# Optimization experiments

Hardware: AMD Instinct MI355X
Metric: run time of the kernel (lower is better)

## Reference

```python
"""Hybrid diffusion / flow-matching backbone: one inference step over two request groups that share all weights.

Each of the DEPTH layers runs four parallel token mixers on the same adaLN-modulated input, taken from one combined input projection:
  A  2-D neighbourhood attention with a learned relative-position bias,
  B  grouped-query attention with RMS-normalised q/k and 2-D axial rotary positions,
  C  short gated convolution,
  D  multi-scale centred pooling.
Each branch is projected to D_MODEL, the branches are merged by per-channel sigmoid gates, and one output projection follows. Next comes a DeepNorm post-LayerNorm residual, then an expert-choice SwiGLU mixture of experts with a second DeepNorm post-LayerNorm residual.

Context tokens read only context tokens and are modulated by c_ctx. Latent tokens read their latent keys plus all cached context keys in one softmax and are modulated by c.

Inputs:
  x_prompt    (BATCH, SEQ, D_MODEL)          context tokens of new requests (group i)
  x_sample    (DEC_BATCH, DEC_SEQ, D_MODEL)  noisy latent tokens, grid width GRID_W (group ii)
  cache_na_k, cache_na_v    (DEC_BATCH, DEPTH, PAST_LEN, NA_HEADS, HEAD_DIM)
  cache_gqa_k, cache_gqa_v  (DEC_BATCH, DEPTH, PAST_LEN, GQA_KV_HEADS, HEAD_DIM)  (keys RMS-normalised, no position)
  c           (DEC_BATCH, D_MODEL)           conditioning vector of the latent requests
  c_ctx       (D_MODEL,)                     learned modulation vector of context tokens
  weights, each stacked with a leading DEPTH axis.

Returns the tuple
  (y_prompt    (BATCH, SEQ, D_MODEL),
   y_sample    (DEC_BATCH, DEC_SEQ, D_MODEL),
   state_na_k  (BATCH, DEPTH, SEQ, NA_HEADS, HEAD_DIM),
   state_na_v  (BATCH, DEPTH, SEQ, NA_HEADS, HEAD_DIM),
   state_gqa_k (BATCH, DEPTH, SEQ, GQA_KV_HEADS, HEAD_DIM),
   state_gqa_v (BATCH, DEPTH, SEQ, GQA_KV_HEADS, HEAD_DIM))
"""
import functools
import jax, jax.numpy as jnp
from jax import lax
import numpy as np

D_MODEL = 1024
BATCH = 32
SEQ = 256
DEPTH = 4
DEC_BATCH = 8
DEC_SEQ = 2048
PAST_LEN = 512

GRID_W = 64
HEAD_DIM = 64
NA_HEADS = 8
NA_WIN_R = 8
NA_WIN_C = 16
GQA_HEADS = 8
GQA_KV_HEADS = 2
BRANCH_W = 512
N_BRANCH = 4
CONV_K = 3
POOL_WINDOWS = (2, 4, 8, 16)
POOL_GROUPS = 4
POOL_GW = BRANCH_W // POOL_GROUPS
N_EXPERTS = 16
EXPERT_FF = 1024
EC_CAPACITY = 2
Q_BLOCK = 128
ROPE_THETA = 10000.0
LN_EPS = 1e-6
RMS_EPS = 1e-6
N_MOD = 6
ADA_INIT = 0.5
DEEPNORM_ALPHA = (2 * DEPTH) ** 0.25
DEEPNORM_BETA = (8 * DEPTH) ** -0.25
NA_W = NA_HEADS * HEAD_DIM
GQA_QW = GQA_HEADS * HEAD_DIM
GQA_KW = GQA_KV_HEADS * HEAD_DIM
IN_SIZES = (NA_W, NA_W, NA_W, GQA_QW, GQA_KW, GQA_KW, BRANCH_W, BRANCH_W, BRANCH_W, BRANCH_W, N_BRANCH * D_MODEL)
IN_OFFSETS = tuple(int(v) for v in np.cumsum(IN_SIZES)[:-1])
IN_W = int(sum(IN_SIZES))


def layer_norm(x, g, b):
    xf = x.astype(jnp.float32)
    mu = jnp.mean(xf, -1, keepdims=True)
    var = jnp.mean(jnp.square(xf - mu), -1, keepdims=True)
    return ((xf - mu) * lax.rsqrt(var + LN_EPS) * g + b).astype(x.dtype)


def rms_norm(x, g):
    xf = x.astype(jnp.float32)
    return (xf * lax.rsqrt(jnp.mean(xf * xf, -1, keepdims=True) + RMS_EPS) * g).astype(x.dtype)


def adaln(cvec, w, b):
    return jnp.einsum("bd,dk->bk", jax.nn.silu(cvec), w) + b


def modulate(x, shift, scale):
    return x * (1 + scale) + shift


def _rotate(xh, ang):
    x1, x2 = jnp.split(xh.astype(jnp.float32), 2, axis=-1)
    cos = jnp.cos(ang)[None, :, None, :]
    sin = jnp.sin(ang)[None, :, None, :]
    return jnp.concatenate([x1 * cos - x2 * sin, x1 * sin + x2 * cos], -1)


def axial_rope(x):
    """2-D axial rotary: first half of head dims rotate with row t // GRID_W, second half with column t % GRID_W."""
    L = x.shape[1]
    t = jnp.arange(L)
    n_freq = HEAD_DIM // 4
    inv = ROPE_THETA ** (-jnp.arange(n_freq, dtype=jnp.float32) / n_freq)
    ang_r = (t // GRID_W).astype(jnp.float32)[:, None] * inv
    ang_c = (t % GRID_W).astype(jnp.float32)[:, None] * inv
    xr, xc = jnp.split(x, 2, axis=-1)
    return jnp.concatenate([_rotate(xr, ang_r), _rotate(xc, ang_c)], -1).astype(x.dtype)


def blocked_attention(q, k, v):
    """Bidirectional softmax attention, queries in Q_BLOCK blocks.
    q (B, Lq, H, dh); k, v (B, Lk, G, dh) with H = G * R.  Returns (B, Lq, H * dh)."""
    B, Lq, H, dh = q.shape
    G = k.shape[2]
    R = H // G
    scale = dh ** -0.5
    nb = Lq // Q_BLOCK
    qb = q.reshape(B, nb, Q_BLOCK, G, R, dh).transpose(1, 0, 2, 3, 4, 5)

    def one_block(qi):
        s = jnp.einsum("bqgrd,bkgd->bgrqk", qi, k, preferred_element_type=jnp.float32) * scale
        p = jax.nn.softmax(s, axis=-1).astype(v.dtype)
        return jnp.einsum("bgrqk,bkgd->bqgrd", p, v)

    o = lax.map(one_block, qb)
    return o.transpose(1, 0, 2, 3, 4, 5).reshape(B, Lq, H * dh)


def neighbourhood_attention(q, k, v, kc, vc, rpb):
    """Latent 2-D neighbourhood attention plus all context keys in one softmax.
    q, k, v (B, L, H, dh) on a (L // GRID_W, GRID_W) grid; kc, vc (B, P, H, dh) context;
    rpb (H, 2*NA_WIN_R-1, 2*NA_WIN_C-1) bias over 2-D offsets (latent keys only)."""
    B, L, H, dh = q.shape
    rows = L // GRID_W
    wr = min(NA_WIN_R, rows)
    wc = NA_WIN_C
    scale = dh ** -0.5
    qg = q.reshape(B, rows, GRID_W, H, dh).transpose(1, 0, 2, 3, 4)
    kg = k.reshape(B, rows, GRID_W, H, dh)
    vg = v.reshape(B, rows, GRID_W, H, dh)
    cols = np.arange(GRID_W)
    col_start = np.clip(cols - wc // 2, 0, GRID_W - wc)
    col_idx = col_start[:, None] + np.arange(wc)[None, :]
    col_rel = col_idx - cols[:, None] + (NA_WIN_C - 1)
    row_starts = jnp.asarray(np.clip(np.arange(rows) - wr // 2, 0, rows - wr), jnp.int32)
    row_ids = jnp.arange(rows, dtype=jnp.int32)

    def one_row(args):
        qr, r, rs = args
        k_rows = lax.dynamic_slice_in_dim(kg, rs, wr, axis=1)
        v_rows = lax.dynamic_slice_in_dim(vg, rs, wr, axis=1)
        k_win = k_rows[:, :, col_idx]
        v_win = v_rows[:, :, col_idx]
        row_rel = rs + jnp.arange(wr) - r + (NA_WIN_R - 1)
        bias = rpb[:, row_rel[:, None, None], col_rel[None, :, :]]
        s_loc = jnp.einsum("bqhd,biqjhd->bhqij", qr, k_win, preferred_element_type=jnp.float32) * scale
        s_loc = s_loc + bias.transpose(0, 2, 1, 3)[None]
        s_ctx = jnp.einsum("bqhd,bphd->bhqp", qr, kc, preferred_element_type=jnp.float32) * scale
        s = jnp.concatenate([s_loc.reshape(B, H, GRID_W, wr * wc), s_ctx], axis=-1)
        p = jax.nn.softmax(s, axis=-1).astype(v.dtype)
        p_loc = p[..., : wr * wc].reshape(B, H, GRID_W, wr, wc)
        p_ctx = p[..., wr * wc:]
        return (jnp.einsum("bhqij,biqjhd->bqhd", p_loc, v_win)
                + jnp.einsum("bhqp,bphd->bqhd", p_ctx, vc))

    o = lax.map(one_row, (qg, row_ids, row_starts))
    return o.transpose(1, 0, 2, 3, 4).reshape(B, L, H * dh)


def short_conv(xb, xc, xh, w, b):
    """y = B * conv3(C * h), depthwise centred width-3 convolution over positions."""
    u = xc * xh
    y = lax.conv_general_dilated(u, w[:, None, :], window_strides=(1,),
                                 padding=[(CONV_K // 2, CONV_K // 2)],
                                 dimension_numbers=("NWC", "WIO", "NWC"),
                                 feature_group_count=BRANCH_W) + b
    return xb * y


def multiscale_pool(u, w_grp, scale):
    """Four channel groups: centred mean over 2/4/8/16 positions minus the token, per-group linear, per-channel scale."""
    B, L, _ = u.shape
    uf = u.astype(jnp.float32)
    cs = jnp.concatenate([jnp.zeros((B, 1, BRANCH_W), jnp.float32), jnp.cumsum(uf, axis=1)], axis=1)
    t = jnp.arange(L)
    outs = []
    for g, win in enumerate(POOL_WINDOWS):
        lo = jnp.clip(t - win // 2, 0, L)
        hi = jnp.clip(t + win // 2, 0, L)
        sl = slice(g * POOL_GW, (g + 1) * POOL_GW)
        csg = cs[..., sl]
        cnt = (hi - lo).astype(jnp.float32)[None, :, None]
        outs.append((csg[:, hi] - csg[:, lo]) / cnt - uf[..., sl])
    pooled = jnp.stack(outs, axis=2).astype(u.dtype)
    mixed = jnp.einsum("blgc,gcd->blgd", pooled, w_grp)
    return mixed.reshape(B, L, BRANCH_W) * scale


def merge_branches(branches, gate_logits, w_branch, w_out):
    """Project each branch to D_MODEL, merge with per-channel sigmoid gates, then one output projection."""
    B, L, _ = gate_logits.shape
    bstack = jnp.stack(branches, axis=2)
    proj = jnp.einsum("blnc,ncd->blnd", bstack, w_branch)
    gates = jax.nn.sigmoid(gate_logits.reshape(B, L, N_BRANCH, D_MODEL))
    merged = jnp.sum(gates * proj, axis=2)
    return jnp.einsum("bld,de->ble", merged, w_out)


def split_inputs(h, w_in):
    return jnp.split(jnp.einsum("bld,dk->blk", h, w_in), IN_OFFSETS, axis=-1)


def mixer_context(h, p):
    """Context path: every mixer reads context tokens only; no positions."""
    B, L, _ = h.shape
    (na_q, na_k, na_v, g_q, g_k, g_v, cv_b, cv_c, cv_h, pl_u, gate_logits) = split_inputs(h, p["w_in"])
    na_q = na_q.reshape(B, L, NA_HEADS, HEAD_DIM)
    na_k = na_k.reshape(B, L, NA_HEADS, HEAD_DIM)
    na_v = na_v.reshape(B, L, NA_HEADS, HEAD_DIM)
    o_na = blocked_attention(na_q, na_k, na_v)
    g_q = rms_norm(g_q.reshape(B, L, GQA_HEADS, HEAD_DIM), p["qn_g"])
    g_k = rms_norm(g_k.reshape(B, L, GQA_KV_HEADS, HEAD_DIM), p["kn_g"])
    g_v = g_v.reshape(B, L, GQA_KV_HEADS, HEAD_DIM)
    o_gqa = blocked_attention(g_q, g_k, g_v)
    o_conv = short_conv(cv_b, cv_c, cv_h, p["conv_w"], p["conv_b"])
    o_pool = multiscale_pool(pl_u, p["pool_w"], p["pool_scale"])
    y = merge_branches((o_na, o_gqa, o_conv, o_pool), gate_logits, p["w_branch"], p["w_out"])
    return y, (na_k, na_v, g_k, g_v)


def mixer_latent(h, p, na_kc, na_vc, gqa_kc, gqa_vc):
    """Latent path: latent tokens read latent keys (grid positions) plus all cached context keys."""
    B, L, _ = h.shape
    (na_q, na_k, na_v, g_q, g_k, g_v, cv_b, cv_c, cv_h, pl_u, gate_logits) = split_inputs(h, p["w_in"])
    o_na = neighbourhood_attention(na_q.reshape(B, L, NA_HEADS, HEAD_DIM),
                                   na_k.reshape(B, L, NA_HEADS, HEAD_DIM),
                                   na_v.reshape(B, L, NA_HEADS, HEAD_DIM),
                                   na_kc, na_vc, p["na_rpb"])
    g_q = axial_rope(rms_norm(g_q.reshape(B, L, GQA_HEADS, HEAD_DIM), p["qn_g"]))
    g_k = axial_rope(rms_norm(g_k.reshape(B, L, GQA_KV_HEADS, HEAD_DIM), p["kn_g"]))
    g_v = g_v.reshape(B, L, GQA_KV_HEADS, HEAD_DIM)
    o_gqa = blocked_attention(g_q, jnp.concatenate([g_k, gqa_kc], axis=1),
                              jnp.concatenate([g_v, gqa_vc], axis=1))
    o_conv = short_conv(cv_b, cv_c, cv_h, p["conv_w"], p["conv_b"])
    o_pool = multiscale_pool(pl_u, p["pool_w"], p["pool_scale"])
    y = merge_branches((o_na, o_gqa, o_conv, o_pool), gate_logits, p["w_branch"], p["w_out"])
    return y, None


def expert_choice_moe(x, w_router, w_gate, w_up, w_down):
    """Expert-choice routing over all tokens of x as one routed set; each expert takes its top-C tokens."""
    B, L, D = x.shape
    n = B * L
    cap = EC_CAPACITY * n // N_EXPERTS
    xt = x.reshape(n, D)
    aff = jax.nn.softmax(jnp.einsum("nd,de->ne", xt, w_router, preferred_element_type=jnp.float32), axis=-1)
    g, idx = lax.top_k(aff.T, cap)
    xs = xt[idx]
    hdn = jax.nn.silu(jnp.einsum("ecd,edf->ecf", xs, w_gate)) * jnp.einsum("ecd,edf->ecf", xs, w_up)
    ye = jnp.einsum("ecf,efd->ecd", hdn, w_down) * g[..., None].astype(x.dtype)
    y = jnp.zeros_like(xt).at[idx.reshape(-1)].add(ye.reshape(-1, D))
    return y.reshape(B, L, D)


def post_norm_layer(x, mod, mix_fn, p):
    """x <- LN(alpha*x + gate*mixer(mod(x))); x <- LN(alpha*x + gate*moe(mod(x)))."""
    shift1, scale1, gate1, shift2, scale2, gate2 = jnp.split(mod, N_MOD, axis=-1)
    y_mix, ctx = mix_fn(modulate(x, shift1, scale1))
    x = layer_norm(DEEPNORM_ALPHA * x + gate1 * y_mix, p["ln1_g"], p["ln1_b"])
    y_ff = expert_choice_moe(modulate(x, shift2, scale2), p["w_router"], p["w_gate"], p["w_up"], p["w_down"])
    x = layer_norm(DEEPNORM_ALPHA * x + gate2 * y_ff, p["ln2_g"], p["ln2_b"])
    return x, ctx


def setup_inputs(seed: int = 0) -> dict:
    key = jax.random.key(seed)
    ks = jax.random.split(key, 32)
    nrm = lambda k, s: jax.random.normal(k, s, jnp.float32)
    D = D_MODEL
    return {
        "x_prompt": nrm(ks[0], (BATCH, SEQ, D)),
        "x_sample": nrm(ks[1], (DEC_BATCH, DEC_SEQ, D)),
        "cache_na_k": nrm(ks[2], (DEC_BATCH, DEPTH, PAST_LEN, NA_HEADS, HEAD_DIM)),
        "cache_na_v": nrm(ks[3], (DEC_BATCH, DEPTH, PAST_LEN, NA_HEADS, HEAD_DIM)),
        "cache_gqa_k": nrm(ks[4], (DEC_BATCH, DEPTH, PAST_LEN, GQA_KV_HEADS, HEAD_DIM)),
        "cache_gqa_v": nrm(ks[5], (DEC_BATCH, DEPTH, PAST_LEN, GQA_KV_HEADS, HEAD_DIM)),
        "c": nrm(ks[6], (DEC_BATCH, D)),
        "c_ctx": nrm(ks[7], (D,)),
        "w_ada": nrm(ks[8], (DEPTH, D, N_MOD * D)) * (ADA_INIT * D ** -0.5),
        "b_ada": nrm(ks[9], (DEPTH, N_MOD * D)) * 0.01,
        "w_in": nrm(ks[10], (DEPTH, D, IN_W)) * D ** -0.5,
        "na_rpb": nrm(ks[11], (DEPTH, NA_HEADS, 2 * NA_WIN_R - 1, 2 * NA_WIN_C - 1)) * 0.1,
        "qn_g": 1.0 + 0.01 * nrm(ks[12], (DEPTH, HEAD_DIM)),
        "kn_g": 1.0 + 0.01 * nrm(ks[13], (DEPTH, HEAD_DIM)),
        "conv_w": nrm(ks[14], (DEPTH, CONV_K, BRANCH_W)) * CONV_K ** -0.5,
        "conv_b": nrm(ks[15], (DEPTH, BRANCH_W)) * 0.01,
        "pool_w": nrm(ks[16], (DEPTH, POOL_GROUPS, POOL_GW, POOL_GW)) * POOL_GW ** -0.5,
        "pool_scale": 1.0 + 0.01 * nrm(ks[17], (DEPTH, BRANCH_W)),
        "w_branch": nrm(ks[18], (DEPTH, N_BRANCH, BRANCH_W, D)) * BRANCH_W ** -0.5,
        "w_out": nrm(ks[19], (DEPTH, D, D)) * (DEEPNORM_BETA * D ** -0.5),
        "ln1_g": 1.0 + 0.01 * nrm(ks[20], (DEPTH, D)),
        "ln1_b": 0.01 * nrm(ks[21], (DEPTH, D)),
        "ln2_g": 1.0 + 0.01 * nrm(ks[22], (DEPTH, D)),
        "ln2_b": 0.01 * nrm(ks[23], (DEPTH, D)),
        "w_router": nrm(ks[24], (DEPTH, D, N_EXPERTS)) * D ** -0.5,
        "w_gate": nrm(ks[25], (DEPTH, N_EXPERTS, D, EXPERT_FF)) * D ** -0.5,
        "w_up": nrm(ks[26], (DEPTH, N_EXPERTS, D, EXPERT_FF)) * D ** -0.5,
        "w_down": nrm(ks[27], (DEPTH, N_EXPERTS, EXPERT_FF, D)) * (DEEPNORM_BETA * EXPERT_FF ** -0.5),
    }


def reference(x_prompt, x_sample, cache_na_k, cache_na_v, cache_gqa_k, cache_gqa_v, c, c_ctx,
              w_ada, b_ada, w_in, na_rpb, qn_g, kn_g, conv_w, conv_b, pool_w, pool_scale,
              w_branch, w_out, ln1_g, ln1_b, ln2_g, ln2_b, w_router, w_gate, w_up, w_down):
    y_p = x_prompt
    y_s = x_sample
    na_k_list, na_v_list, gqa_k_list, gqa_v_list = [], [], [], []
    for l in range(DEPTH):
        p = {"w_in": w_in[l], "na_rpb": na_rpb[l], "qn_g": qn_g[l], "kn_g": kn_g[l],
             "conv_w": conv_w[l], "conv_b": conv_b[l], "pool_w": pool_w[l], "pool_scale": pool_scale[l],
             "w_branch": w_branch[l], "w_out": w_out[l], "ln1_g": ln1_g[l], "ln1_b": ln1_b[l],
             "ln2_g": ln2_g[l], "ln2_b": ln2_b[l], "w_router": w_router[l], "w_gate": w_gate[l],
             "w_up": w_up[l], "w_down": w_down[l]}
        mod_ctx = adaln(c_ctx[None, :], w_ada[l], b_ada[l])[:, None, :]
        mod_lat = adaln(c, w_ada[l], b_ada[l])[:, None, :]
        y_p, (k_na, v_na, k_g, v_g) = post_norm_layer(y_p, mod_ctx, functools.partial(mixer_context, p=p), p)
        na_k_list.append(k_na)
        na_v_list.append(v_na)
        gqa_k_list.append(k_g)
        gqa_v_list.append(v_g)
        mix_lat = functools.partial(mixer_latent, p=p, na_kc=cache_na_k[:, l], na_vc=cache_na_v[:, l],
                                    gqa_kc=cache_gqa_k[:, l], gqa_vc=cache_gqa_v[:, l])
        y_s, _ = post_norm_layer(y_s, mod_lat, mix_lat, p)
    state_na_k = jnp.stack(na_k_list, axis=1)
    state_na_v = jnp.stack(na_v_list, axis=1)
    state_gqa_k = jnp.stack(gqa_k_list, axis=1)
    state_gqa_v = jnp.stack(gqa_v_list, axis=1)
    return (y_p, y_s, state_na_k, state_na_v, state_gqa_k, state_gqa_v)
```

## Files before the change

kernel.hip:

```cpp
#include <hip/hip_runtime.h>
#include <cstdio>
#include <cstdint>

#ifndef MK_ONE_LAUNCH
#define MK_ONE_LAUNCH 1
#endif

#define LAS __attribute__((address_space(3)))
typedef unsigned short bf16_t;
typedef short bf16x8 __attribute__((ext_vector_type(8)));
typedef float f32x4 __attribute__((ext_vector_type(4)));
typedef float f32x16 __attribute__((ext_vector_type(16)));
typedef unsigned u32x4 __attribute__((ext_vector_type(4)));
typedef unsigned u32x2 __attribute__((ext_vector_type(2)));

constexpr int D = 1024, NCTX = 8192, NLAT = 16384, NTOK = 24576, DEPTH = 4, INW = 8448;
constexpr int C_NAQ = 0, C_NAK = 512, C_NAV = 1024, C_GQ = 1536, C_GK = 2048, C_GV = 2176, C_CVB = 2304, C_CVC = 2816, C_CVH = 3328, C_PLU = 3840, C_GATE = 4352;
constexpr int BRW = 2048;
constexpr float ALPHA = 1.6817928305074290f;
constexpr float LOG2E = 1.4426950408889634f;
constexpr float C2 = 0.125f * 1.4426950408889634f;
constexpr size_t O_X = 0, O_SNAK = (size_t)NTOK * D, O_SNAV = O_SNAK + 16777216, O_SGK = O_SNAV + 16777216, O_SGV = O_SGK + 4194304, O_END = O_SGV + 4194304;
constexpr size_t MiB = 1u << 20;
constexpr size_t WS_CTL = 0, CTL_BYTES = 1 * MiB;
constexpr size_t WS_MOD = 1 * MiB;
constexpr size_t WS_ROPE = 2 * MiB - 16384;
constexpr size_t WS_AFF = 2 * MiB, WS_AFFT = WS_AFF + 1572864, WS_SLOT = WS_AFFT + 1572864, WS_IDX = WS_SLOT + 1572864;
constexpr size_t WS_WI = 8 * MiB, WS_WBR = 74 * MiB, WS_WO = 90 * MiB;
constexpr size_t WS_WGU8 = 98 * MiB, WS_WD8 = 226 * MiB, WS_WI8 = 290 * MiB, WS_H8 = 306 * MiB;
constexpr size_t WS_CNAK = 482 * MiB, WS_CNAV = 498 * MiB, WS_CGK = 514 * MiB, WS_CGV = 518 * MiB;
constexpr size_t WS_H = 522 * MiB, WS_BIG = 570 * MiB, WS_V = WS_BIG, WS_HDN = WS_BIG + 96 * MiB, WS_YE = WS_BIG + 192 * MiB;
constexpr size_t WS_BR = 966 * MiB, WS_MRG = 1062 * MiB, WS_XB = 1110 * MiB, WS_END = 1158 * MiB;
static_assert(WS_IDX + 49152 * 4 <= WS_WI && WS_BIG + (size_t)NTOK * INW * 2 <= WS_BR, "ws map");
constexpr int CW_BAR = 4096;
constexpr int RING_BYTES = 131072, MISC_OFF = RING_BYTES + 320, LDS_BYTES = 147456;

struct Args { const float* in[28]; float* out; unsigned char* ws; int ph_lo, ph_hi; };
enum { I_XP = 0, I_XS, I_CNAK, I_CNAV, I_CGK, I_CGV, I_C, I_CCTX, I_WADA, I_BADA, I_WIN, I_RPB, I_QNG, I_KNG, I_CONVW, I_CONVB, I_POOLW, I_POOLS, I_WBR, I_WOUT, I_LN1G, I_LN1B, I_LN2G, I_LN2B, I_WR, I_WG, I_WU, I_WDN };

#define LDS_WAIT() asm volatile("s_waitcnt lgkmcnt(0)" ::: "memory")
__device__ __forceinline__ unsigned cvt_pk_bf16(float lo, float hi) { unsigned r; asm("v_cvt_pk_bf16_f32 %0, %1, %2" : "=v"(r) : "v"(lo), "v"(hi)); return r; }
typedef _Float16 h16x2 __attribute__((ext_vector_type(2)));
__device__ __forceinline__ unsigned cvt_pk_f16(float lo, float hi) { const h16x2 v = {(_Float16)lo, (_Float16)hi}; return __builtin_bit_cast(unsigned, v); }
__device__ __forceinline__ float h16lo(unsigned w) { return (float)__builtin_bit_cast(h16x2, w)[0]; }
__device__ __forceinline__ float h16hi(unsigned w) { return (float)__builtin_bit_cast(h16x2, w)[1]; }
__device__ __forceinline__ unsigned cvt4_fp8(float a, float b, float c, float d) { int w = 0; w = __builtin_amdgcn_cvt_pk_fp8_f32(a, b, w, false); w = __builtin_amdgcn_cvt_pk_fp8_f32(c, d, w, true); return (unsigned)w; }
constexpr float W8_SCALE = 64.0f;
__device__ __forceinline__ float bflo(unsigned w) { return __uint_as_float(w << 16); }
__device__ __forceinline__ float bfhi(unsigned w) { return __uint_as_float(w & 0xffff0000u); }
__device__ __forceinline__ int opaque_v(int v) { asm volatile("" : "+v"(v)); return v; }
__device__ __forceinline__ int opaque_s(int v) { v = __builtin_amdgcn_readfirstlane(v); asm volatile("" : "+s"(v)); return v; }
__device__ __forceinline__ float wave_sum(float v) {
#pragma unroll
    for (int o = 1; o < 64; o <<= 1) v += __shfl_xor(v, o);
    return v;
}
__device__ __forceinline__ float fast_exp2(float x) { return __builtin_amdgcn_exp2f(x); }
__device__ __forceinline__ float sigmoidf_(float z) { return __builtin_amdgcn_rcpf(1.0f + fast_exp2(-z * LOG2E)); }
__device__ __forceinline__ int modrow_of_tok(int tok) { return tok < NCTX ? 0 : 1 + ((tok - NCTX) >> 11); }

#define XB_TMO      128
#define XB_XCNT(j)  (256  + 64 * (j))
#define XB_XSUB(j)  (1280 + 64 * (j))
#define XB_XGEN(j)  (2304 + 64 * (j))
#define XB_TOP      3328
#define XB_TOPGEN   3392
#define XCD_BAR_WORDS 3456
#define XB_SPIN_CAP (1u << 18)
__device__ __forceinline__ unsigned xb_ld(unsigned* p)              { return __hip_atomic_load(p, __ATOMIC_RELAXED, __HIP_MEMORY_SCOPE_AGENT); }
__device__ __forceinline__ unsigned xb_add(unsigned* p, unsigned v) { return __hip_atomic_fetch_add(p, v, __ATOMIC_RELAXED, __HIP_MEMORY_SCOPE_AGENT); }
__device__ __forceinline__ unsigned xb_xcc_id() { return (unsigned)__builtin_amdgcn_s_getreg((3 << 11) | 20) & 0xFu; }
#define XB_SPIN(cond, bar) do { unsigned _sp = 0; while (cond) { __builtin_amdgcn_s_sleep(1); \
    if ((++_sp & 255u) == 0u) { if (xb_ld(&(bar)[XB_TMO])) break; if (_sp > XB_SPIN_CAP) { atomicAdd(&(bar)[XB_TMO], 1u); break; } } } } while (0)
struct XcdBarrier { unsigned* bar; unsigned x; volatile LAS unsigned* st; };
__device__ __forceinline__ XcdBarrier xcd_barrier_post(unsigned* bar, volatile LAS unsigned* st) {
    XcdBarrier b; b.bar = bar; b.x = xb_xcc_id(); b.st = st;
    if (threadIdx.x == 0) (void)xb_add(&bar[XB_XCNT(b.x)], 1u);
    return b;
}
__device__ __forceinline__ void xcd_barrier_complete(unsigned* bar, unsigned x, unsigned& nloc, unsigned& nx) {
    const unsigned G = gridDim.x * gridDim.y * gridDim.z;
    unsigned sum, cnt, mine, sp = 0u;
    for (;;) {
        sum = 0u; cnt = 0u; mine = 0u;
#pragma unroll
        for (unsigned j = 0; j < 16; ++j) { const unsigned c = xb_ld(&bar[XB_XCNT(j)]); sum += c; cnt += (c > 0u) ? 1u : 0u; mine = (j == x) ? c : mine; }
        if (sum == G) break;
        __builtin_amdgcn_s_sleep(1);
        if ((++sp & 255u) == 0u) { if (xb_ld(&bar[XB_TMO])) break; if (sp > XB_SPIN_CAP) { atomicAdd(&bar[XB_TMO], 1u); break; } }
    }
    nloc = mine > 0u ? mine : 1u; nx = cnt > 0u ? cnt : 1u;
}
__device__ __forceinline__ void xcd_barrier(const XcdBarrier& b) {
    asm volatile("s_waitcnt vmcnt(0)" ::: "memory");
    __syncthreads();
    if (threadIdx.x == 0) {
        unsigned* bar = b.bar;
        __builtin_amdgcn_s_waitcnt(0);
        unsigned nloc = b.st[0], nx = b.st[1];
        if (nloc == 0u) { xcd_barrier_complete(bar, b.x, nloc, nx); b.st[0] = nloc; b.st[1] = nx; }
        const unsigned old = xb_add(&bar[XB_XSUB(b.x)], 1u);
        const unsigned gen = old / nloc;
        if (old + 1u == (gen + 1u) * nloc) {
            __builtin_amdgcn_fence(__ATOMIC_RELEASE, "agent");
            asm volatile("s_waitcnt vmcnt(0)" ::: "memory");
            const unsigned og = xb_add(&bar[XB_TOP], 1u);
            const unsigned tg = og / nx;
            if (og + 1u == (tg + 1u) * nx) xb_add(&bar[XB_TOPGEN], 1u);
            else XB_SPIN(xb_ld(&bar[XB_TOPGEN]) == tg, bar);
            __builtin_amdgcn_fence(__ATOMIC_ACQUIRE, "agent");
            xb_add(&bar[XB_XGEN(b.x)], 1u);
            asm volatile("s_waitcnt vmcnt(0)" ::: "memory");
        } else {
            XB_SPIN(xb_ld(&bar[XB_XGEN(b.x)]) == gen, bar);
            __builtin_amdgcn_fence(__ATOMIC_ACQUIRE, "agent");
            asm volatile("s_waitcnt vmcnt(0)" ::: "memory");
        }
    }
    __syncthreads();
}

namespace pg8 {
constexpr int BM = 256, BK = 64, HALF = 128, HTB = HALF * BK * 2, STAGE_BYTES = 8 * HTB;
__device__ __forceinline__ int lds_byte(int r, int c) { const int st = (r >> 4) * 2 + (c >> 5), rr = r & 15, cc = c & 31, ob = rr * 64 + cc * 2; return st * 1024 + (ob ^ (((ob >> 9) & 1) << 5)); }
__device__ __forceinline__ void stage_rc(int b, int& R, int& C) { const int st = b / 1024, sb = b % 1024, swz = sb ^ (((sb >> 9) & 1) << 5); R = (st >> 1) * 16 + swz / 64; C = (st & 1) * 32 + (swz % 64) / 2; }
__device__ __forceinline__ int perm32(int rho) { const int n = rho >> 4, i = rho & 15; return 8 * (i >> 2) + 4 * n + (i & 3); }
__device__ __forceinline__ int xcd_remap(int L, int nwg) { const int q = nwg >> 3, r = nwg & 7, xcd = L & 7, off = L >> 3; return (xcd < r ? xcd * (q + 1) : r * (q + 1) + (xcd - r) * q) + off; }

struct GUnit { const char* A; const char* B; int pm, pn, aux, rowbase; };

template <class Epi, class Sched>
__device__ __forceinline__ void gemm_phase(LAS unsigned char* lds, const int K, const Sched& S, const Epi& E) {
    const int tid = opaque_v((int)threadIdx.x), wid = __builtin_amdgcn_readfirstlane(tid >> 6), lane = tid & 63, wr = wid >> 2, wc = wid & 3, fr = lane & 15, fq = lane >> 4;
    const int nt = K / BK;
    int sR[2], sC[2]; unsigned voffB[2];
#pragma unroll
    for (int i = 0; i < 2; ++i) { int R, C; stage_rc(tid * 16 + i * 8192, R, C); const int Rb = Epi::PERM ? ((R & ~31) + perm32(R & 31)) : R; sR[i] = R; sC[i] = C; voffB[i] = (unsigned)(Rb * K + C) * 2u; }
    const size_t kstep = (size_t)(BK * 2);
    const size_t hstep = (size_t)HALF * K * 2;
    const unsigned ldsw = (unsigned)wid * 1024u;
    const int aoff = lds_byte(wr * 64 + fr, fq * 8), boff = lds_byte(wc * 32 + fr, fq * 8);
#define PG8_SA(b, h) (((b) * 2 + (h)) * HTB)
#define PG8_SB(b, h) ((4 + (b) * 2 + (h)) * HTB)
#define PG8_STAGE(bufoff, gbase, v0, v1) do { \
        __builtin_amdgcn_global_load_lds((const unsigned*)((const char*)(gbase) + (v0)), (LAS unsigned*)(lds + (bufoff) + ldsw), 16, 0, 0); \
        __builtin_amdgcn_global_load_lds((const unsigned*)((const char*)(gbase) + (v1)), (LAS unsigned*)(lds + (bufoff) + ldsw + 8192), 16, 0, 0); } while (0)
#define PG8_STAGE_B(bufoff, gbase) PG8_STAGE(bufoff, gbase, voffB[0], voffB[1])
#define PG8_LDA(dst, b, h) do { _Pragma("unroll") for (int m = 0; m < 4; ++m) _Pragma("unroll") for (int k = 0; k < 2; ++k) dst[m][k] = *(const LAS bf16x8*)(lds + PG8_SA(b, h) + aoff + m * 2048 + k * 1024); } while (0)
#define PG8_LDB(dst, b, h) do { _Pragma("unroll") for (int n = 0; n < 2; ++n) _Pragma("unroll") for (int k = 0; k < 2; ++k) dst[n][k] = *(const LAS bf16x8*)(lds + PG8_SB(b, h) + boff + n * 2048 + k * 1024); } while (0)
#define PG8_MMA(ai, bj, At, Bt) do { __builtin_amdgcn_s_setprio(1); _Pragma("unroll") for (int m = 0; m < 4; ++m) _Pragma("unroll") for (int n = 0; n < 2; ++n) { \
        if constexpr (Epi::FP8) { typedef int v4i_ __attribute__((ext_vector_type(4))); typedef int v8i_ __attribute__((ext_vector_type(8))); \
            const v8i_ wf = __builtin_shufflevector(__builtin_bit_cast(v4i_, Bt[n][0]), __builtin_bit_cast(v4i_, Bt[n][1]), 0, 1, 2, 3, 4, 5, 6, 7); \
            const v8i_ af = __builtin_shufflevector(__builtin_bit_cast(v4i_, At[m][0]), __builtin_bit_cast(v4i_, At[m][1]), 0, 1, 2, 3, 4, 5, 6, 7); \
            asm volatile("v_mfma_scale_f32_16x16x128_f8f6f4 %0, %1, %2, %0, %3, %4 op_sel_hi:[0,0,0]" : "+v"(acc[ai][bj][m][n]) : "v"(wf), "v"(af), "v"(scl_w), "v"(scl_a)); \
        } else { _Pragma("unroll") for (int k = 0; k < 2; ++k) acc[ai][bj][m][n] = __builtin_amdgcn_mfma_f32_16x16x32_bf16(Bt[n][k], At[m][k], acc[ai][bj][m][n], 0, 0, 0); } } \
        __builtin_amdgcn_s_setprio(0); } while (0)
#define PG8_WAIT_V(n) asm volatile("s_waitcnt vmcnt(" #n ")" ::: "memory")
#define PG8_WAIT_L(n) asm volatile("s_waitcnt lgkmcnt(" #n ")" ::: "memory")
#define PG8_BAR __builtin_amdgcn_s_barrier()
#define PG8_SCHED __builtin_amdgcn_sched_barrier(0)
    GUnit cur, nxt; int ui = 0;
    if (!S.next(0, cur)) return;
    const int scl_w = 0x79797979, scl_a = 0x7f7f7f7f;
    (void)scl_w; (void)scl_a;
    f32x4 acc[2][2][4][2];
#pragma unroll
    for (int a = 0; a < 2; ++a)
#pragma unroll
        for (int b = 0; b < 2; ++b)
#pragma unroll
            for (int m = 0; m < 4; ++m)
#pragma unroll
                for (int n = 0; n < 2; ++n) acc[a][b][m][n] = (f32x4){0.f, 0.f, 0.f, 0.f};
    bf16x8 At[4][2], B0[2][2], B1[2][2];
    unsigned vA00, vA01, vA10, vA11, vN00 = 0, vN01 = 0, vN10 = 0, vN11 = 0;
    vA00 = S.a_off(cur, sR[0], sC[0]); vA01 = S.a_off(cur, sR[1], sC[1]);
    if constexpr (Sched::GATHER) { vA10 = S.a_off(cur, HALF + sR[0], sC[0]); vA11 = S.a_off(cur, HALF + sR[1], sC[1]); } else { vA10 = vA00; vA11 = vA01; }
    const size_t hA = Sched::GATHER ? (size_t)0 : S.a_hstep();
    const char* cA = cur.A; const char* cB = cur.B;
    PG8_STAGE_B(PG8_SB(0, 0), cB); PG8_STAGE_B(PG8_SB(0, 1), cB + hstep); PG8_STAGE(PG8_SA(0, 0), cA, vA00, vA01); PG8_STAGE(PG8_SA(0, 1), cA + hA, vA10, vA11);
    if (wr == 1) PG8_BAR;
    PG8_WAIT_V(2); PG8_BAR;
    PG8_STAGE_B(PG8_SB(1, 0), cB + kstep); PG8_STAGE(PG8_SA(1, 0), cA + kstep, vA00, vA01); PG8_STAGE_B(PG8_SB(1, 1), cB + hstep + kstep);
    PG8_WAIT_V(6); PG8_BAR;
    for (;;) {
        const bool has_next = S.next(ui + 1, nxt);
        const char* nA = has_next ? nxt.A : cA; const char* nB = has_next ? nxt.B : cB;
        if constexpr (Sched::GATHER) { vN00 = vA00; vN01 = vA01; vN10 = vA10; vN11 = vA11;
            if (has_next) { vN00 = S.a_off(nxt, sR[0], sC[0]); vN01 = S.a_off(nxt, sR[1], sC[1]); vN10 = S.a_off(nxt, HALF + sR[0], sC[0]); vN11 = S.a_off(nxt, HALF + sR[1], sC[1]); } }
        for (int t = 0; t < nt; t += 2) {
            const bool last = (t == nt - 2);
            const char* a1 = cA + (size_t)(t + 1) * kstep;
            const char* a2 = last ? nA : cA + (size_t)(t + 2) * kstep; const char* b2 = last ? nB : cB + (size_t)(t + 2) * kstep;
            const char* a3 = a2 + kstep; const char* b3 = b2 + kstep;
            PG8_LDB(B0, 0, 0); PG8_LDB(B1, 0, 1); PG8_SCHED; PG8_LDA(At, 0, 0); PG8_STAGE(PG8_SA(1, 1), a1 + hA, vA10, vA11);
            if constexpr (Sched::GATHER) { if (last) { vA00 = vN00; vA01 = vN01; vA10 = vN10; vA11 = vN11; } }
            PG8_WAIT_V(8); PG8_WAIT_L(0); PG8_BAR; PG8_MMA(0, 0, At, B0); PG8_MMA(0, 1, At, B1); PG8_BAR; PG8_SCHED;
            PG8_LDA(At, 0, 1); PG8_STAGE_B(PG8_SB(0, 0), b2); PG8_STAGE_B(PG8_SB(0, 1), b2 + hstep); PG8_STAGE(PG8_SA(0, 0), a2, vA00, vA01);
            PG8_WAIT_V(8); PG8_WAIT_L(0); PG8_BAR; PG8_MMA(1, 0, At, B0); PG8_MMA(1, 1, At, B1); PG8_BAR; PG8_SCHED;
            PG8_LDB(B0, 1, 0); PG8_LDB(B1, 1, 1); PG8_SCHED; PG8_LDA(At, 1, 0); PG8_STAGE(PG8_SA(0, 1), a2 + hA, vA10, vA11);
            PG8_WAIT_V(8); PG8_WAIT_L(0); PG8_BAR; PG8_MMA(0, 0, At, B0); PG8_MMA(0, 1, At, B1); PG8_BAR; PG8_SCHED;
            PG8_LDA(At, 1, 1); PG8_STAGE_B(PG8_SB(1, 0), b3); PG8_STAGE_B(PG8_SB(1, 1), b3 + hstep); PG8_STAGE(PG8_SA(1, 0), a3, vA00, vA01);
            PG8_WAIT_V(8); PG8_WAIT_L(0); PG8_BAR; PG8_MMA(1, 0, At, B0); PG8_MMA(1, 1, At, B1); PG8_BAR; PG8_SCHED;
        }
        if (wr == 0) PG8_BAR;
        if constexpr (Epi::FP8) asm volatile("s_nop 15\n\ts_nop 15" ::: "memory");
        const bool reset = E(acc, cur, wr, wc, fr, fq);
        if (!has_next) break;
        if (reset) {
#pragma unroll
            for (int a = 0; a < 2; ++a)
#pragma unroll
                for (int b = 0; b < 2; ++b)
#pragma unroll
                    for (int m = 0; m < 4; ++m)
#pragma unroll
                        for (int n = 0; n < 2; ++n) acc[a][b][m][n] = (f32x4){0.f, 0.f, 0.f, 0.f};
        }
        cur = nxt; cA = nA; cB = nB; ++ui;
        if (wr == 1) PG8_BAR;
    }
    PG8_WAIT_V(0);
    PG8_BAR;
#undef PG8_SA
#undef PG8_SB
#undef PG8_STAGE
#undef PG8_STAGE_B
#undef PG8_LDA
#undef PG8_LDB
#undef PG8_MMA
#undef PG8_WAIT_V
#undef PG8_WAIT_L
#undef PG8_BAR
#undef PG8_SCHED
}

struct SchedLin {
    static constexpr bool GATHER = false;
    int G, c, nM, nN, nsub; const char* A; const char* B; int lda, K; size_t asub, bsub;
    __device__ __forceinline__ size_t a_hstep() const { return (size_t)HALF * lda * 2; }
    __device__ __forceinline__ bool next(int i, GUnit& u) const {
        const int j = i / nsub, nb = i - j * nsub; const int L = j * G + c; const int nwg = nM * nN; if (L >= nwg) return false;
        const int wg = xcd_remap(L, nwg), nig = 8 * nN, gid = wg / nig, fm = gid * 8, rem = wg - gid * nig, gsz = (nM - fm) < 8 ? (nM - fm) : 8;
        u.pm = fm + rem % gsz; u.pn = rem / gsz; u.aux = nb; u.rowbase = u.pm * BM;
        u.A = A + (size_t)u.pm * BM * lda * 2 + nb * asub; u.B = B + (size_t)u.pn * BM * K * 2 + nb * bsub; return true;
    }
    __device__ __forceinline__ unsigned a_off(const GUnit&, int row, int col) const { return (unsigned)(row * lda + col) * 2u; }
};
struct SchedGU {
    static constexpr bool GATHER = true;
    int G, c; const char* H; const char* W; const int* idx;
    __device__ __forceinline__ size_t a_hstep() const { return 0; }
    __device__ __forceinline__ bool next(int i, GUnit& u) const {
        const int L = i * G + c; if (L >= 1536) return false;
        const int wg = xcd_remap(L, 1536); int e, pm, pn, lb;
        if (wg < 1024) { e = wg >> 6; const int r = wg & 63; pm = r & 7; pn = r >> 3; lb = 16384 + e * 2048; }
        else { const int w2 = wg - 1024; e = w2 >> 5; const int r = w2 & 31; pm = r & 3; pn = r >> 2; lb = e * 1024; }
        u.pm = pm; u.pn = pn; u.aux = e; u.rowbase = lb + pm * BM; u.A = H; u.B = W + ((size_t)e * 2048 + (size_t)pn * BM) * 1024; return true;
    }
    __device__ __forceinline__ unsigned a_off(const GUnit& u, int row, int col) const { return (unsigned)(idx[u.rowbase + row] * 512 + col) * 2u; }
};
struct SchedDown {
    static constexpr bool GATHER = false;
    int G, c; const char* A; const char* W;
    __device__ __forceinline__ size_t a_hstep() const { return (size_t)HALF * 1024; }
    __device__ __forceinline__ bool next(int i, GUnit& u) const {
        const int L = i * G + c; if (L >= 768) return false;
        const int wg = xcd_remap(L, 768); const int pm = wg >> 2, pn = wg & 3; const int e = pm < 64 ? (pm >> 2) : ((pm - 64) >> 3);
        u.pm = pm; u.pn = pn; u.aux = e; u.rowbase = pm * BM; u.A = A + (size_t)pm * BM * 1024; u.B = W + ((size_t)e * 1024 + (size_t)pn * BM) * 1024; return true;
    }
    __device__ __forceinline__ unsigned a_off(const GUnit&, int row, int col) const { return (unsigned)(row * 512 + col) * 2u; }
};

struct EpiWin {
    static constexpr bool PERM = true, FP8 = false; bf16_t* BIG; float* out; int layer;
    __device__ __forceinline__ bool operator()(f32x4 (&acc)[2][2][4][2], const GUnit& u, int wr, int wc, int fr, int fq) const {
        const int pm = u.pm, pn = u.pn;
#pragma unroll
        for (int bj = 0; bj < 2; ++bj) {
            const int col = pn * BM + bj * HALF + wc * 32 + 8 * fq;
            float* sp = nullptr; int spitch = 0, scol = 0;
            if (pm < 32) {
                if (col >= C_NAK && col < C_NAV) { sp = out + O_SNAK; spitch = 512; scol = col - C_NAK; }
                else if (col >= C_NAV && col < C_GQ) { sp = out + O_SNAV; spitch = 512; scol = col - C_NAV; }
                else if (col >= C_GV && col < C_CVB) { sp = out + O_SGV; spitch = 128; scol = col - C_GV; }
            }
#pragma unroll
            for (int ai = 0; ai < 2; ++ai)
#pragma unroll
                for (int m = 0; m < 4; ++m) {
                    const int t = ai * HALF + wr * 64 + m * 16 + fr; const size_t row = (size_t)pm * BM + t;
                    const f32x4 v0 = acc[ai][bj][m][0], v1 = acc[ai][bj][m][1];
                    u32x4 w; w.x = cvt_pk_bf16(v0[0], v0[1]); w.y = cvt_pk_bf16(v0[2], v0[3]); w.z = cvt_pk_bf16(v1[0], v1[1]); w.w = cvt_pk_bf16(v1[2], v1[3]);
                    *(u32x4*)(BIG + row * INW + col) = w;
                    if (sp) { float* o = sp + ((size_t)(pm * 4 + layer) * 256 + t) * spitch + scol; *(f32x4*)o = v0; *(f32x4*)(o + 4) = v1; }
                }
        }
        return true;
    }
};
struct EpiWinGate {
    static constexpr bool PERM = true, FP8 = true; bf16_t* BIG;
    __device__ __forceinline__ bool operator()(f32x4 (&acc)[2][2][4][2], const GUnit& u, int wr, int wc, int fr, int fq) const {
#pragma unroll
        for (int bj = 0; bj < 2; ++bj) {
            const int col = C_GATE + u.pn * BM + bj * HALF + wc * 32 + 8 * fq;
#pragma unroll
            for (int ai = 0; ai < 2; ++ai)
#pragma unroll
                for (int m = 0; m < 4; ++m) {
                    const size_t row = (size_t)u.pm * BM + ai * HALF + wr * 64 + m * 16 + fr;
                    f32x4 v0 = acc[ai][bj][m][0], v1 = acc[ai][bj][m][1];
#pragma unroll
                    for (int j = 0; j < 4; ++j) { v0[j] = fmaxf(sigmoidf_(v0[j]), 1e-30f); v1[j] = fmaxf(sigmoidf_(v1[j]), 1e-30f); }
                    u32x4 w; w.x = cvt_pk_bf16(v0[0], v0[1]); w.y = cvt_pk_bf16(v0[2], v0[3]); w.z = cvt_pk_bf16(v1[0], v1[1]); w.w = cvt_pk_bf16(v1[2], v1[3]);
                    *(u32x4*)(BIG + row * INW + col) = w;
                }
        }
        return true;
    }
};
struct EpiBranch {
    static constexpr bool PERM = true, FP8 = false; const bf16_t* BIG; bf16_t* MRG;
    __device__ __forceinline__ bool operator()(f32x4 (&acc)[2][2][4][2], const GUnit& u, int wr, int wc, int fr, int fq) const {
        const int nb = u.aux; const bool last = nb == 3; const int dofs = last ? 0 : 1024;
#pragma unroll
        for (int ai = 0; ai < 2; ++ai) {
            const size_t row0 = (size_t)u.pm * BM + ai * HALF + wr * 64 + fr; const int col0 = u.pn * BM + wc * 32 + 8 * fq;
            const bf16_t* gp = BIG + row0 * INW + C_GATE + nb * 1024 + col0;
#pragma unroll
            for (int bj = 0; bj < 2; ++bj) {
                u32x4 g0[4], g1[4];
#pragma unroll
                for (int m = 0; m < 4; ++m) { g0[m] = *(const u32x4*)(gp + (size_t)m * 16 * INW + bj * HALF); g1[m] = *(const u32x4*)(gp + (size_t)m * 16 * INW + bj * HALF + dofs); }
#pragma unroll
                for (int m = 0; m < 4; ++m) {
                    const u32x4 a = g0[m], b = g1[m];
                    float s[8] = {bflo(a.x), bfhi(a.x), bflo(a.y), bfhi(a.y), bflo(a.z), bfhi(a.z), bflo(a.w), bfhi(a.w)};
                    const float d[8] = {bflo(b.x), bfhi(b.x), bflo(b.y), bfhi(b.y), bflo(b.z), bfhi(b.z), bflo(b.w), bfhi(b.w)};
#pragma unroll
                    for (int j = 0; j < 8; ++j) s[j] = last ? s[j] : s[j] * __builtin_amdgcn_rcpf(d[j]);
                    f32x4 v0 = acc[ai][bj][m][0], v1 = acc[ai][bj][m][1];
#pragma unroll
                    for (int j = 0; j < 4; ++j) { v0[j] *= s[j]; v1[j] *= s[4 + j]; }
                    acc[ai][bj][m][0] = v0; acc[ai][bj][m][1] = v1;
                    if (last) { u32x4 w; w.x = cvt_pk_bf16(v0[0], v0[1]); w.y = cvt_pk_bf16(v0[2], v0[3]); w.z = cvt_pk_bf16(v1[0], v1[1]); w.w = cvt_pk_bf16(v1[2], v1[3]);
                        *(u32x4*)(MRG + (row0 + m * 16) * D + col0 + bj * HALF) = w; }
                }
                asm volatile("" ::: "memory");
            }
        }
        return last;
    }
};
struct EpiWout {
    static constexpr bool PERM = true, FP8 = false; const bf16_t* x; const float* mod; bf16_t* V;
    __device__ __forceinline__ bool operator()(f32x4 (&acc)[2][2][4][2], const GUnit& u, int wr, int wc, int fr, int fq) const {
        const int mr = u.pm < 32 ? 0 : 1 + ((u.pm - 32) >> 3); const float* g1 = mod + mr * 6144 + 2048;
#pragma unroll
        for (int bj = 0; bj < 2; ++bj) {
            const int col = u.pn * BM + bj * HALF + wc * 32 + 8 * fq; const f32x4 gv0 = *(const f32x4*)(g1 + col), gv1 = *(const f32x4*)(g1 + col + 4);
            const size_t off0 = ((size_t)u.pm * BM + wr * 64 + fr) * D + col;
#pragma unroll
            for (int ai = 0; ai < 2; ++ai) {
                u32x4 xv[4];
#pragma unroll
                for (int m = 0; m < 4; ++m) xv[m] = *(const u32x4*)(x + off0 + (size_t)(ai * HALF + m * 16) * D);
#pragma unroll
                for (int m = 0; m < 4; ++m) { const u32x4 a = xv[m]; const f32x4 x0 = {h16lo(a.x), h16hi(a.x), h16lo(a.y), h16hi(a.y)}, x1 = {h16lo(a.z), h16hi(a.z), h16lo(a.w), h16hi(a.w)};
                    const f32x4 v0 = ALPHA * x0 + gv0 * acc[ai][bj][m][0], v1 = ALPHA * x1 + gv1 * acc[ai][bj][m][1];
                    u32x4 w; w.x = cvt_pk_f16(v0[0], v0[1]); w.y = cvt_pk_f16(v0[2], v0[3]); w.z = cvt_pk_f16(v1[0], v1[1]); w.w = cvt_pk_f16(v1[2], v1[3]);
                    *(u32x4*)(V + off0 + (size_t)(ai * HALF + m * 16) * D) = w; }
                asm volatile("" ::: "memory");
            }
        }
        return true;
    }
};
struct EpiGU {
    static constexpr bool PERM = true, FP8 = true; unsigned char* HDN8;
    __device__ __forceinline__ bool operator()(f32x4 (&acc)[2][2][4][2], const GUnit& u, int wr, int wc, int fr, int fq) const {
#pragma unroll
        for (int ai = 0; ai < 2; ++ai)
#pragma unroll
            for (int m = 0; m < 4; ++m) { const size_t row = (size_t)u.rowbase + ai * HALF + wr * 64 + m * 16 + fr; float h[8];
#pragma unroll
                for (int n = 0; n < 2; ++n)
#pragma unroll
                    for (int j = 0; j < 4; ++j) { const float g = acc[ai][0][m][n][j], up = acc[ai][1][m][n][j]; h[4 * n + j] = g * sigmoidf_(g) * up; }
                u32x2 w; w.x = cvt4_fp8(h[0], h[1], h[2], h[3]); w.y = cvt4_fp8(h[4], h[5], h[6], h[7]);
                *(u32x2*)(HDN8 + row * 1024 + u.pn * HALF + wc * 32 + 8 * fq) = w; }
        return true;
    }
};
struct EpiDown {
    static constexpr bool PERM = true, FP8 = true; bf16_t* YE;
    __device__ __forceinline__ bool operator()(f32x4 (&acc)[2][2][4][2], const GUnit& u, int wr, int wc, int fr, int fq) const {
#pragma unroll
        for (int ai = 0; ai < 2; ++ai)
#pragma unroll
            for (int m = 0; m < 4; ++m) { const size_t row = (size_t)u.rowbase + ai * HALF + wr * 64 + m * 16 + fr;
#pragma unroll
                for (int bj = 0; bj < 2; ++bj) { const f32x4 v0 = acc[ai][bj][m][0], v1 = acc[ai][bj][m][1];
                    u32x4 w; w.x = cvt_pk_bf16(v0[0], v0[1]); w.y = cvt_pk_bf16(v0[2], v0[3]); w.z = cvt_pk_bf16(v1[0], v1[1]); w.w = cvt_pk_bf16(v1[2], v1[3]);
                    *(u32x4*)(YE + row * 1024 + u.pn * BM + bj * HALF + wc * 32 + 8 * fq) = w; } }
        return true;
    }
};
}

struct AUnit { int opitch; const bf16_t* q; bf16_t* o; const bf16_t* k0; const bf16_t* v0; const bf16_t* k1; const bf16_t* v1; int pitch0, pitch1, nt0, nt1, na, qrow0, krow0; const float* rpb; };
constexpr int KP = 72;
constexpr int VPB = 192;
constexpr int ATT_KBUF = 64 * KP * 2, ATT_VBUF = 64 * VPB, ATT_K = 0, ATT_V = 2 * ATT_KBUF, ATT_RPB = ATT_V + 2 * ATT_VBUF;
typedef short v4i16_t __attribute__((ext_vector_type(4)));
__device__ __forceinline__ u32x2 vtr(const LAS unsigned char* p) { return __builtin_bit_cast(u32x2, __builtin_amdgcn_ds_read_tr16_b64_v4i16((LAS v4i16_t*)p)); }

template <int VAR, bool NA> __device__ __forceinline__ void attn_unit(LAS unsigned char* lds, const AUnit& u) {
    const int tid = opaque_v((int)threadIdx.x), lane = tid & 63, r32 = lane & 31, hh = lane >> 5; const int wid = __builtin_amdgcn_readfirstlane(tid >> 6);
    LAS float* rpbS = (LAS float*)(lds + ATT_RPB);
    bf16x8 qf[4];
    { const bf16_t* qp = u.q + (size_t)(wid * 32 + r32) * INW + hh * 8;
#pragma unroll
      for (int ks = 0; ks < 4; ++ks) qf[ks] = *(const bf16x8*)(qp + ks * 16); }
    if (NA) for (int i = tid; i < 465; i += 512) rpbS[i] = u.rpb[i];
    asm volatile("" :: "v"(qf[0]), "v"(qf[1]), "v"(qf[2]), "v"(qf[3]));
    const int skey = tid >> 3, sch = tid & 7, NT = u.nt0 + u.nt1;
    u32x4 kA, vA, kB, vB;
#define ATT_LOAD(t, KR, VR) do { if (VAR & 4) break; const bf16_t *kp_, *vp_; if ((t) < u.nt0) { const size_t o_ = (size_t)((t) * 64 + skey) * u.pitch0 + sch * 8; kp_ = u.k0 + o_; vp_ = u.v0 + o_; } \
        else { const size_t o_ = (size_t)(((t) - u.nt0) * 64 + skey) * u.pitch1 + sch * 8; kp_ = u.k1 + o_; vp_ = u.v1 + o_; } KR = *(const u32x4*)kp_; VR = *(const u32x4*)vp_; } while (0)
#define ATT_WRITE(b, KR, VR) do { if (VAR & 4) break; *(LAS u32x4*)(lds + ATT_K + (b) * ATT_KBUF + skey * (KP * 2) + sch * 16) = KR; *(LAS u32x4*)(lds + ATT_V + (b) * ATT_VBUF + skey * VPB + sch * 16) = VR; } while (0)
#define ATT_SYNC() do { asm volatile("s_waitcnt lgkmcnt(0)" ::: "memory"); if (!(VAR & 16)) __builtin_amdgcn_s_barrier(); asm volatile("" ::: "memory"); } while (0)
    ATT_LOAD(0, kA, vA); if (NT > 1) ATT_LOAD(1, kB, vB);
    ATT_WRITE(0, kA, vA);
    ATT_SYNC();
    float mrun = -1e30f, lrun = 0.f; f32x16 o0 = {}, o1 = {};
    const int qr = u.qrow0 + (wid >> 1), qc = 32 * (wid & 1) + r32;
    const int rs = min(max(qr - 4, 0), 24), cs = min(max(qc - 8, 0), 48);
    const int vtoff = (4 * hh + ((lane & 15) >> 2)) * VPB + (16 * ((lane >> 4) & 1) + 4 * (lane & 3)) * 2;
#define ATT_COMPUTE(t) do { \
        const bool local = NA && (t) < u.nt0; const int krow = u.krow0 + (t); \
        const bool active = !local || (krow >= rs && krow < rs + 8); \
        if (active) { \
            const LAS unsigned char* Kb = lds + ATT_K + ((t) & 1) * ATT_KBUF; const LAS unsigned char* Vb = lds + ATT_V + ((t) & 1) * ATT_VBUF + vtoff; \
            f32x16 p0 = {}, p1 = {}; \
            _Pragma("unroll") for (int ks = 0; ks < 4; ++ks) { \
                const bf16x8 a0 = *(const LAS bf16x8*)(Kb + r32 * (KP * 2) + (ks * 16 + hh * 8) * 2); \
                const bf16x8 a1 = *(const LAS bf16x8*)(Kb + (32 + r32) * (KP * 2) + (ks * 16 + hh * 8) * 2); \
                if (VAR & 8) { p0[ks] += __builtin_bit_cast(f32x4, a0)[0]; p1[ks] += __builtin_bit_cast(f32x4, a1)[1]; } else { \
                p0 = __builtin_amdgcn_mfma_f32_32x32x16_bf16(a0, qf[ks], p0, 0, 0, 0); \
                p1 = __builtin_amdgcn_mfma_f32_32x32x16_bf16(a1, qf[ks], p1, 0, 0, 0); } } \
            if (!(VAR & 2)) { float rsum; \
              if (local) { \
                const LAS float* br = rpbS + (krow - qr + 7) * 31 + (15 - qc); \
                _Pragma("unroll") for (int i = 0; i < 16; ++i) { const int kc = (i & 3) + 8 * (i >> 2) + 4 * hh; \
                    { const bool ok = kc >= cs && kc < cs + 16; const float b = ok ? br[kc] : 0.f; p0[i] = ok ? p0[i] * C2 + b * LOG2E : -INFINITY; } \
                    { const int kc1 = kc + 32; const bool ok = kc1 >= cs && kc1 < cs + 16; const float b = ok ? br[kc1] : 0.f; p1[i] = ok ? p1[i] * C2 + b * LOG2E : -INFINITY; } } \
                float mt = __builtin_fmaxf(p0[0], p1[0]); \
                _Pragma("unroll") for (int i = 1; i < 16; ++i) mt = __builtin_fmaxf(__builtin_fmaxf(mt, p0[i]), p1[i]); \
                mt = fmaxf(mt, __shfl_xor(mt, 32)); \
                if (__any(mt > mrun + 8.0f)) { const float mn = fmaxf(mrun, mt), al = fast_exp2(mrun - mn); mrun = mn; lrun *= al; \
                    _Pragma("unroll") for (int i = 0; i < 16; ++i) { o0[i] *= al; o1[i] *= al; } } \
                _Pragma("unroll") for (int i = 0; i < 16; ++i) { p0[i] = fast_exp2(p0[i] - mrun); p1[i] = fast_exp2(p1[i] - mrun); } \
              } else { \
                float mt = __builtin_fmaxf(p0[0], p1[0]); \
                _Pragma("unroll") for (int i = 1; i < 16; ++i) mt = __builtin_fmaxf(__builtin_fmaxf(mt, p0[i]), p1[i]); \
                mt = fmaxf(mt, __shfl_xor(mt, 32)) * C2; \
                if (__any(mt > mrun + 8.0f)) {                   \
                    const float mn = fmaxf(mrun, mt), al = fast_exp2(mrun - mn); mrun = mn; lrun *= al; \
                    _Pragma("unroll") for (int i = 0; i < 16; ++i) { o0[i] *= al; o1[i] *= al; } } \
                const float nm = -mrun; \
                _Pragma("unroll") for (int i = 0; i < 16; ++i) { p0[i] = fast_exp2(__builtin_fmaf(p0[i], C2, nm)); p1[i] = fast_exp2(__builtin_fmaf(p1[i], C2, nm)); } \
              } \
              { typedef float f32x2_ __attribute__((ext_vector_type(2))); f32x2_ sa = {p0[0], p0[1]}, sb = {p1[0], p1[1]}; \
                _Pragma("unroll") for (int i = 2; i < 16; i += 2) { sa += (f32x2_){p0[i], p0[i + 1]}; sb += (f32x2_){p1[i], p1[i + 1]}; } \
                sa += sb; rsum = sa[0] + sa[1]; } \
              lrun += rsum; } \
            bf16x8 pf[4]; \
            _Pragma("unroll") for (int s = 0; s < 2; ++s) { \
                u32x4 w; w.x = cvt_pk_bf16(p0[8 * s + 0], p0[8 * s + 1]); w.y = cvt_pk_bf16(p0[8 * s + 2], p0[8 * s + 3]); w.z = cvt_pk_bf16(p0[8 * s + 4], p0[8 * s + 5]); w.w = cvt_pk_bf16(p0[8 * s + 6], p0[8 * s + 7]); \
                pf[s] = __builtin_bit_cast(bf16x8, w); \
                u32x4 x; x.x = cvt_pk_bf16(p1[8 * s + 0], p1[8 * s + 1]); x.y = cvt_pk_bf16(p1[8 * s + 2], p1[8 * s + 3]); x.z = cvt_pk_bf16(p1[8 * s + 4], p1[8 * s + 5]); x.w = cvt_pk_bf16(p1[8 * s + 6], p1[8 * s + 7]); \
                pf[2 + s] = __builtin_bit_cast(bf16x8, x); } \
            _Pragma("unroll") for (int s = 0; s < 4; ++s) { \
                const LAS unsigned char* vp = Vb + 16 * s * VPB; \
                { const u32x2 lo = vtr(vp), hi = vtr(vp + 8 * VPB); const u32x4 w = {lo.x, lo.y, hi.x, hi.y}; \
                  if (VAR & 8) o0[s] += __builtin_bit_cast(f32x4, w)[0] * __builtin_bit_cast(f32x4, pf[s])[1]; else o0 = __builtin_amdgcn_mfma_f32_32x32x16_bf16(__builtin_bit_cast(bf16x8, w), pf[s], o0, 0, 0, 0); } \
                { const u32x2 lo = vtr(vp + 64), hi = vtr(vp + 8 * VPB + 64); const u32x4 w = {lo.x, lo.y, hi.x, hi.y}; \
                  if (VAR & 8) o1[s] += __builtin_bit_cast(f32x4, w)[2] * __builtin_bit_cast(f32x4, pf[s])[3]; else o1 = __builtin_amdgcn_mfma_f32_32x32x16_bf16(__builtin_bit_cast(bf16x8, w), pf[s], o1, 0, 0, 0); } } \
        } } while (0)
    for (int t = 0; t < NT; t += 2) {
        if (t + 2 < NT) ATT_LOAD(t + 2, kA, vA);
        ATT_COMPUTE(t);
        if (t + 1 < NT) ATT_WRITE(1, kB, vB);
        ATT_SYNC();
        if (t + 1 >= NT) break;
        if (t + 3 < NT) ATT_LOAD(t + 3, kB, vB);
        ATT_COMPUTE(t + 1);
        if (t + 2 < NT) ATT_WRITE(0, kA, vA);
        ATT_SYNC();
    }
    const float ltot = lrun + __shfl_xor(lrun, 32), inv = 1.0f / ltot;
    bf16_t* op = u.o + (size_t)(wid * 32 + r32) * u.opitch + 4 * hh;
#pragma unroll
    for (int g = 0; g < 4; ++g) {
        u32x2 w; w.x = cvt_pk_bf16(o0[4 * g] * inv, o0[4 * g + 1] * inv); w.y = cvt_pk_bf16(o0[4 * g + 2] * inv, o0[4 * g + 3] * inv); *(u32x2*)(op + 8 * g) = w;
        u32x2 x; x.x = cvt_pk_bf16(o1[4 * g] * inv, o1[4 * g + 1] * inv); x.y = cvt_pk_bf16(o1[4 * g + 2] * inv, o1[4 * g + 3] * inv); *(u32x2*)(op + 32 + 8 * g) = x;
    }
#undef ATT_LOAD
#undef ATT_WRITE
#undef ATT_SYNC
#undef ATT_COMPUTE
}

template <int VAR> __device__ __forceinline__ void ph_attention(const Args& a, int l, LAS unsigned char* lds, int G, int bx) {
    const bf16_t* BIG = (const bf16_t*)(a.ws + WS_BIG); bf16_t* BR = VAR ? (bf16_t*)(a.ws + WS_H) : (bf16_t*)(a.ws + WS_BR); const int BRW_ = VAR ? 1024 : BRW;
    for (int i = 0;; ++i) {
        const int au = i * G + bx; if (au >= 1536) break;
        AUnit u; u.k1 = nullptr; u.v1 = nullptr; u.pitch1 = 0; u.nt1 = 0; u.na = 0; u.qrow0 = 0; u.krow0 = 0; u.rpb = nullptr; u.pitch0 = INW;
        if (au < 512) {
            const int b = au >> 6, h = (au >> 3) & 7, qb = au & 7; const size_t rq = (size_t)NCTX + b * 2048 + qb * 256, rk = (size_t)NCTX + b * 2048;
            u.q = BIG + rq * INW + C_GQ + h * 64; u.o = BR + rq * BRW_ + 512 + h * 64;
            u.k0 = BIG + rk * INW + C_GK + (h >> 2) * 64; u.v0 = BIG + rk * INW + C_GV + (h >> 2) * 64; u.nt0 = 32;
            const size_t co = (size_t)((b * 4 + l) * 512) * 128 + (h >> 2) * 64;
            u.k1 = (const bf16_t*)(a.ws + WS_CGK) + co; u.v1 = (const bf16_t*)(a.ws + WS_CGV) + co; u.pitch1 = 128; u.nt1 = 8;
        } else if (au < 1024) {
            const int a2 = au - 512, b = a2 >> 6, h = (a2 >> 3) & 7, rq4 = a2 & 7; const size_t rq = (size_t)NCTX + b * 2048 + rq4 * 256;
            u.q = BIG + rq * INW + C_NAQ + h * 64; u.o = BR + rq * BRW_ + h * 64;
            u.qrow0 = 4 * rq4; u.krow0 = min(max(4 * rq4 - 4, 0), 24); const int kend = min(max(4 * rq4 - 1, 0), 24) + 8; u.nt0 = kend - u.krow0;
            const size_t rk = (size_t)NCTX + b * 2048 + u.krow0 * 64;
            u.k0 = BIG + rk * INW + C_NAK + h * 64; u.v0 = BIG + rk * INW + C_NAV + h * 64;
            const size_t co = (size_t)((b * 4 + l) * 512) * 512 + h * 64;
            u.k1 = (const bf16_t*)(a.ws + WS_CNAK) + co; u.v1 = (const bf16_t*)(a.ws + WS_CNAV) + co; u.pitch1 = 512; u.nt1 = 8;
            u.na = 1; u.rpb = a.in[I_RPB] + (size_t)(l * 8 + h) * 465;
        } else {
            const int a3 = au - 1024, kind = a3 >> 8, b = (a3 & 255) >> 3, h = a3 & 7; const size_t rq = (size_t)b * 256;
            if (kind == 0) { u.q = BIG + rq * INW + C_NAQ + h * 64; u.k0 = BIG + rq * INW + C_NAK + h * 64; u.v0 = BIG + rq * INW + C_NAV + h * 64; u.o = BR + rq * BRW_ + h * 64; }
            else { u.q = BIG + rq * INW + C_GQ + h * 64; u.k0 = BIG + rq * INW + C_GK + (h >> 2) * 64; u.v0 = BIG + rq * INW + C_GV + (h >> 2) * 64; u.o = BR + rq * BRW_ + 512 + h * 64; }
            u.nt0 = 4;
        }
        u.opitch = BRW_; if (u.na) attn_unit<VAR, true>(lds, u); else attn_unit<VAR, false>(lds, u);
    }
}

__device__ __forceinline__ void transpose_item(const float* W, int K, int N, void* WT, int mode, LAS float* scr, int item, int lane, bool fp8 = false, int ncols = 0) {
    const int nblk = (ncols ? ncols : N) >> 5, kb = item / nblk, nb = item - kb * nblk, k0 = kb << 6, n0 = nb << 5;
#pragma unroll 8
    for (int i = 0; i < 32; ++i) { const int kk = 2 * i + (lane >> 5); scr[kk * 33 + (lane & 31)] = W[(size_t)(k0 + kk) * N + n0 + (lane & 31)]; }
    LDS_WAIT();
    const int c = lane & 7;
#pragma unroll
    for (int j = 0; j < 4; ++j) { const int n = (lane >> 3) + 8 * j, nn = n0 + n; const int orow = mode == 0 ? nn : (((nn >> 7) << 8) + (nn & 127) + (mode == 2 ? 128 : 0));
        const LAS float* s = scr + (8 * c) * 33 + n;
        if (fp8) { u32x2 o; o.x = cvt4_fp8(s[0 * 33] * W8_SCALE, s[1 * 33] * W8_SCALE, s[2 * 33] * W8_SCALE, s[3 * 33] * W8_SCALE); o.y = cvt4_fp8(s[4 * 33] * W8_SCALE, s[5 * 33] * W8_SCALE, s[6 * 33] * W8_SCALE, s[7 * 33] * W8_SCALE);
            *(u32x2*)((unsigned char*)WT + (size_t)orow * K + k0 + 8 * c) = o; }
        else { u32x4 o; o.x = cvt_pk_bf16(s[0 * 33], s[1 * 33]); o.y = cvt_pk_bf16(s[2 * 33], s[3 * 33]); o.z = cvt_pk_bf16(s[4 * 33], s[5 * 33]); o.w = cvt_pk_bf16(s[6 * 33], s[7 * 33]);
            *(u32x4*)((bf16_t*)WT + (size_t)orow * K + k0 + 8 * c) = o; } }
    LDS_WAIT();
}
constexpr int NI_WINB = 16 * 136, NI_WIN8 = 16 * 128, NI_WIN = NI_WINB + NI_WIN8, NI_BR = 3 * 256, NI_WO = 512, NI_E = 16 * 512, LAYER_ITEMS = NI_WIN + NI_BR + NI_WO + 3 * NI_E;
constexpr int NT_ITEMS = DEPTH * LAYER_ITEMS, NF_ITEMS = 1024, NC_ITEMS = 40960, P0_ITEMS = NT_ITEMS + NF_ITEMS + NC_ITEMS;

__device__ __forceinline__ void ph_prologue(const Args& a, LAS unsigned char* lds, int G, int bx, int tid, int wave, int lane) {
    { const int gt = bx * 512 + tid;
      if (gt < 1024) { const int pos = gt >> 4, f = gt & 15; const double invd = exp10(-(double)f * 0.25);
          const float ang = (float)pos * (float)invd; const double x = (double)ang;
          const double k = rint(x * 0.15915494309189535); const double r = fma(-k, 6.283185307179586, x) - k * 2.4492935982947064e-16;
          const double r2 = r * r; double ts = r, ss = r, tc = 1.0, sc = 1.0;
          for (int q = 1; q <= 14; ++q) { ts *= -r2 / (double)((2 * q) * (2 * q + 1)); ss += ts; tc *= -r2 / (double)((2 * q - 1) * (2 * q)); sc += tc; }
          float* rt = (float*)(a.ws + WS_ROPE); rt[2 * gt] = (float)sc; rt[2 * gt + 1] = (float)ss; } }
    if (bx < 384) {
        LAS float* sil = (LAS float*)lds; LAS float* part = (LAS float*)(lds + 36864);
        for (int i = tid; i < 9 * 1024; i += 512) { const int r = i >> 10, d = i & 1023; const float cv = r == 0 ? a.in[I_CCTX][d] : a.in[I_C][(r - 1) * 1024 + d]; sil[i] = cv * sigmoidf_(cv); }
        __syncthreads();
        for (int it = bx; it < 384; it += G) { const int l = it / 96, cg = it - l * 96;
            float acc[9];
#pragma unroll
            for (int r = 0; r < 9; ++r) acc[r] = 0.f;
            const float* wp = a.in[I_WADA] + ((size_t)l * 1024 + wave * 128) * 6144 + cg * 64 + lane;
#pragma unroll 8
            for (int d = 0; d < 128; ++d) { const float wv = wp[(size_t)d * 6144];
#pragma unroll
                for (int r = 0; r < 9; ++r) acc[r] += sil[r * 1024 + wave * 128 + d] * wv; }
#pragma unroll
            for (int r = 0; r < 9; ++r) part[(wave * 9 + r) * 64 + lane] = acc[r];
            __syncthreads();
            for (int i = tid; i < 576; i += 512) { const int r = i >> 6, col = i & 63; float s = a.in[I_BADA][l * 6144 + cg * 64 + col];
#pragma unroll
                for (int w = 0; w < 8; ++w) s += part[(w * 9 + r) * 64 + col];
                ((float*)(a.ws + WS_MOD))[(size_t)(l * 9 + r) * 6144 + cg * 64 + col] = s; }
            __syncthreads();
        }
    }
    __syncthreads();
    LAS float* scr = (LAS float*)(lds + wave * 16384);
    const int gw = bx * 8 + wave, NGW = G * 8;
    for (int it = gw; it < P0_ITEMS; it += NGW) {
        if (it < NT_ITEMS) {
            const int l = it / LAYER_ITEMS; int r = it - l * LAYER_ITEMS;
            if (r < NI_WINB) { transpose_item(a.in[I_WIN] + (size_t)l * 1024 * INW, 1024, INW, (bf16_t*)(a.ws + WS_WI) + (size_t)l * INW * 1024, 0, scr, r, lane, false, C_GATE); continue; } r -= NI_WINB;
            if (r < NI_WIN8) { transpose_item(a.in[I_WIN] + (size_t)l * 1024 * INW + C_GATE, 1024, INW, a.ws + WS_WI8 + (size_t)l * 4096 * 1024, 0, scr, r, lane, true, 4096); continue; } r -= NI_WIN8;
            if (r < NI_BR) { const int n = r >> 8; transpose_item(a.in[I_WBR] + (size_t)(l * 4 + n) * 512 * 1024, 512, 1024, (bf16_t*)(a.ws + WS_WBR) + (size_t)(l * 4 + n) * 1024 * 512, 0, scr, r & 255, lane); continue; } r -= NI_BR;
            if (r < NI_WO) { transpose_item(a.in[I_WOUT] + (size_t)l * 1024 * 1024, 1024, 1024, (bf16_t*)(a.ws + WS_WO) + (size_t)l * 1024 * 1024, 0, scr, r, lane); continue; } r -= NI_WO;
            const int which = r / NI_E; r -= which * NI_E; const int e = r >> 9; r &= 511; const size_t le = (size_t)(l * 16 + e);
            if (which == 0) transpose_item(a.in[I_WG] + le * 1048576, 1024, 1024, a.ws + WS_WGU8 + le * 2097152, 1, scr, r, lane, true);
            else if (which == 1) transpose_item(a.in[I_WU] + le * 1048576, 1024, 1024, a.ws + WS_WGU8 + le * 2097152, 2, scr, r, lane, true);
            else transpose_item(a.in[I_WDN] + le * 1048576, 1024, 1024, a.ws + WS_WD8 + le * 1048576, 0, scr, r, lane, true);
        } else if (it < NT_ITEMS + NF_ITEMS) {
            const int r = it - NT_ITEMS, l = r >> 8, g = (r >> 6) & 3, cb = (r >> 4) & 3, db = r & 15, c0 = cb * 32, d0 = db * 64;
            const float* pw = a.in[I_POOLW] + ((size_t)(l * 4 + g) * 128 + c0) * 128;
#pragma unroll 8
            for (int q = 0; q < 64; ++q) scr[lane + 64 * q] = pw[lane + 64 * q];
            LDS_WAIT();
            float acc[32];
#pragma unroll
            for (int ci = 0; ci < 32; ++ci) acc[ci] = 0.f;
            const float* wb = a.in[I_WBR] + ((size_t)(l * 4 + 3) * 512 + g * 128) * 1024 + d0 + lane; const float* ps = a.in[I_POOLS] + l * 512 + g * 128;
            for (int j = 0; j < 128; ++j) { const float wv = wb[(size_t)j * 1024] * ps[j];
#pragma unroll
                for (int ci = 0; ci < 32; ++ci) acc[ci] += scr[ci * 128 + j] * wv; }
            bf16_t* o = (bf16_t*)(a.ws + WS_WBR) + ((size_t)(l * 4 + 3) * 1024 + d0 + lane) * 512 + g * 128 + c0;
#pragma unroll
            for (int q = 0; q < 4; ++q) { u32x4 w; w.x = cvt_pk_bf16(acc[8 * q], acc[8 * q + 1]); w.y = cvt_pk_bf16(acc[8 * q + 2], acc[8 * q + 3]); w.z = cvt_pk_bf16(acc[8 * q + 4], acc[8 * q + 5]); w.w = cvt_pk_bf16(acc[8 * q + 6], acc[8 * q + 7]);
                *(u32x4*)(o + 8 * q) = w; }
            LDS_WAIT();
        } else {
            int r = it - NT_ITEMS - NF_ITEMS; const float* src; bf16_t* dst;
            if (r < 16384) { src = a.in[I_CNAK]; dst = (bf16_t*)(a.ws + WS_CNAK); }
            else if (r < 32768) { r -= 16384; src = a.in[I_CNAV]; dst = (bf16_t*)(a.ws + WS_CNAV); }
            else if (r < 36864) { r -= 32768; src = a.in[I_CGK]; dst = (bf16_t*)(a.ws + WS_CGK); }
            else { r -= 36864; src = a.in[I_CGV]; dst = (bf16_t*)(a.ws + WS_CGV); }
            const size_t e0 = (size_t)r * 512 + lane * 8; const f32x4 x0 = *(const f32x4*)(src + e0), x1 = *(const f32x4*)(src + e0 + 4);
            u32x4 w; w.x = cvt_pk_bf16(x0[0], x0[1]); w.y = cvt_pk_bf16(x0[2], x0[3]); w.z = cvt_pk_bf16(x1[0], x1[1]); w.w = cvt_pk_bf16(x1[2], x1[3]);
            *(u32x4*)(dst + e0) = w;
        }
    }
}

__device__ __forceinline__ float sum16(float v) { v += __shfl_xor(v, 1); v += __shfl_xor(v, 2); v += __shfl_xor(v, 4); v += __shfl_xor(v, 8); return v; }
__device__ __forceinline__ float sum32(float v) { v = sum16(v); v += __shfl_xor(v, 16); return v; }
__device__ __forceinline__ void ph_x(const Args& a, int l, int gw, int NGW, int lane) {
    const float* mod = (const float*)(a.ws + WS_MOD); bf16_t* H = (bf16_t*)(a.ws + WS_H);
    const int* slot = (const int*)(a.ws + WS_SLOT); const float* aff = (const float*)(a.ws + WS_AFF); const bf16_t* YE = (const bf16_t*)(a.ws + WS_YE);
    const int s = lane & 31, r = lane >> 5;
    for (int t0 = gw * 2; t0 < NTOK; t0 += NGW * 2) {
        const int tok = t0 + r, mr = modrow_of_tok(tok); float* xo = a.out + (size_t)tok * D + 8 * s; bf16_t* xb = (bf16_t*)(a.ws + WS_XB) + (size_t)tok * D + 8 * s; f32x4 x[8];
        if (l == 0) { const float* xi = (tok < NCTX ? a.in[I_XP] + (size_t)tok * D : a.in[I_XS] + (size_t)(tok - NCTX) * D) + 8 * s;
#pragma unroll
            for (int c = 0; c < 4; ++c) { x[2 * c] = *(const f32x4*)(xi + 256 * c); x[2 * c + 1] = *(const f32x4*)(xi + 256 * c + 4); }
        } else {
#pragma unroll
            for (int c = 0; c < 4; ++c) { const u32x4 w = *(const u32x4*)(xb + 256 * c); x[2 * c] = (f32x4){h16lo(w.x), h16hi(w.x), h16lo(w.y), h16hi(w.y)}; x[2 * c + 1] = (f32x4){h16lo(w.z), h16hi(w.z), h16lo(w.w), h16hi(w.w)}; }
            f32x4 acc[8];
#pragma unroll
            for (int j = 0; j < 8; ++j) acc[j] = (f32x4){0.f, 0.f, 0.f, 0.f};
            int sl = -1; float af = 0.f; if (s < 16) { sl = slot[(size_t)s * NTOK + tok]; af = aff[tok * 16 + s]; }
            unsigned m = (unsigned)(__ballot(sl >= 0) >> (32 * r)) & 0xffffu;
            const int ebase = tok < NCTX ? 0 : 16384, ecap = tok < NCTX ? 1024 : 2048;
            while (__any(m != 0u)) {
                const bool valid = m != 0u; const int e = valid ? __builtin_ctz(m) : 0; m &= m - 1u;
                const int si = __shfl(sl, (lane & 32) + e); const float g = valid ? __shfl(af, (lane & 32) + e) : 0.f;
                const bf16_t* yr = YE + (size_t)(ebase + e * ecap + (valid ? si : 0)) * D + 8 * s;
#pragma unroll
                for (int c = 0; c < 4; ++c) { const u32x4 w = *(const u32x4*)(yr + 256 * c);
                    acc[2 * c][0] += g * bflo(w.x); acc[2 * c][1] += g * bfhi(w.x); acc[2 * c][2] += g * bflo(w.y); acc[2 * c][3] += g * bfhi(w.y);
                    acc[2 * c + 1][0] += g * bflo(w.z); acc[2 * c + 1][1] += g * bfhi(w.z); acc[2 * c + 1][2] += g * bflo(w.w); acc[2 * c + 1][3] += g * bfhi(w.w); }
            }
            const float* mp = mod + (size_t)((l - 1) * 9 + mr) * 6144 + 5 * 1024 + 8 * s; float s1 = 0.f;
#pragma unroll
            for (int c = 0; c < 4; ++c)
#pragma unroll
                for (int h = 0; h < 2; ++h) { const int j = 2 * c + h; const f32x4 g2 = *(const f32x4*)(mp + 256 * c + 4 * h); x[j] = ALPHA * x[j] + g2 * acc[j]; s1 += (x[j][0] + x[j][1]) + (x[j][2] + x[j][3]); }
            const float mean = sum32(s1) * (1.f / D); float s2 = 0.f;
#pragma unroll
            for (int j = 0; j < 8; ++j) { x[j] = x[j] - mean; s2 += (x[j][0] * x[j][0] + x[j][1] * x[j][1]) + (x[j][2] * x[j][2] + x[j][3] * x[j][3]); }
            const float rstd = 1.0f / sqrtf(sum32(s2) * (1.f / D) + 1e-6f);
            const float* gp = a.in[I_LN2G] + (l - 1) * 1024 + 8 * s; const float* bp = a.in[I_LN2B] + (l - 1) * 1024 + 8 * s;
#pragma unroll
            for (int c = 0; c < 4; ++c)
#pragma unroll
                for (int h = 0; h < 2; ++h) { const int j = 2 * c + h; x[j] = x[j] * rstd * *(const f32x4*)(gp + 256 * c + 4 * h) + *(const f32x4*)(bp + 256 * c + 4 * h); }
        }
        if (l == DEPTH) {
#pragma unroll
            for (int c = 0; c < 4; ++c) { *(f32x4*)(xo + 256 * c) = x[2 * c]; *(f32x4*)(xo + 256 * c + 4) = x[2 * c + 1]; } }
        else {
#pragma unroll
            for (int c = 0; c < 4; ++c) { u32x4 w; w.x = cvt_pk_f16(x[2 * c][0], x[2 * c][1]); w.y = cvt_pk_f16(x[2 * c][2], x[2 * c][3]); w.z = cvt_pk_f16(x[2 * c + 1][0], x[2 * c + 1][1]); w.w = cvt_pk_f16(x[2 * c + 1][2], x[2 * c + 1][3]); *(u32x4*)(xb + 256 * c) = w; } }
        if (l < DEPTH) { const float* mp = mod + (size_t)(l * 9 + mr) * 6144 + 8 * s; bf16_t* ho = H + (size_t)tok * D + 8 * s; unsigned char* ho8 = a.ws + WS_H8 + (size_t)tok * D + 8 * s;
#pragma unroll
            for (int c = 0; c < 4; ++c) { f32x4 h0, h1;
                { const f32x4 sh = *(const f32x4*)(mp + 256 * c), sc = *(const f32x4*)(mp + 1024 + 256 * c); h0 = x[2 * c] * (1.0f + sc) + sh; }
                { const f32x4 sh = *(const f32x4*)(mp + 256 * c + 4), sc = *(const f32x4*)(mp + 1024 + 256 * c + 4); h1 = x[2 * c + 1] * (1.0f + sc) + sh; }
                u32x4 w; w.x = cvt_pk_bf16(h0[0], h0[1]); w.y = cvt_pk_bf16(h0[2], h0[3]); w.z = cvt_pk_bf16(h1[0], h1[1]); w.w = cvt_pk_bf16(h1[2], h1[3]); *(u32x4*)(ho + 256 * c) = w;
                u32x2 w8; w8.x = cvt4_fp8(h0[0], h0[1], h0[2], h0[3]); w8.y = cvt4_fp8(h1[0], h1[1], h1[2], h1[3]); *(u32x2*)(ho8 + 256 * c) = w8; } }
    }
}

__device__ __forceinline__ void ph_thin(const Args& a, int l, int gw, int NGW, int lane) {
    bf16_t* BIG = (bf16_t*)(a.ws + WS_BIG); bf16_t* BR = (bf16_t*)(a.ws + WS_BR); const float* rope = (const float*)(a.ws + WS_ROPE);
    const int sub = lane & 7, quarter = sub >> 1, c0 = 8 * lane;
    for (int q = gw; q < NTOK / 4; q += NGW) {
        const int tok0 = 4 * q; const bool lat = tok0 >= NCTX; const int t0 = lat ? ((tok0 - NCTX) & 2047) : (tok0 & 255), L = lat ? 2048 : 256;
        bf16_t* row0 = BIG + (size_t)tok0 * INW;
#pragma unroll
        for (int pass = 0; pass < 2; ++pass) {
            if (pass == 1 && lane >= 16) break;
            const float* gp = (pass == 0 ? a.in[I_QNG] : a.in[I_KNG]) + l * 64 + 8 * sub; float gw8[8];
#pragma unroll
            for (int i = 0; i < 8; ++i) gw8[i] = gp[i];
            u32x4 w[4];
#pragma unroll
            for (int k = 0; k < 4; ++k) w[k] = *(const u32x4*)(row0 + (size_t)k * INW + (pass == 0 ? C_GQ : C_GK) + 8 * lane);
#pragma unroll
            for (int k = 0; k < 4; ++k) { const int t = t0 + k; const int pos = quarter < 2 ? (t >> 6) : (t & 63);
                float x[8] = {bflo(w[k].x), bfhi(w[k].x), bflo(w[k].y), bfhi(w[k].y), bflo(w[k].z), bfhi(w[k].z), bflo(w[k].w), bfhi(w[k].w)};
                float ss = 0.f;
#pragma unroll
                for (int i = 0; i < 8; ++i) ss += x[i] * x[i];
                ss += __shfl_xor(ss, 1); ss += __shfl_xor(ss, 2); ss += __shfl_xor(ss, 4);
                const float rn = 1.0f / sqrtf(ss * (1.f / 64.f) + 1e-6f);
#pragma unroll
                for (int i = 0; i < 8; ++i) x[i] = x[i] * rn * gw8[i];
                if (lat) { const float* rp = rope + (pos * 16 + (sub & 1) * 8) * 2;
#pragma unroll
                    for (int i = 0; i < 8; ++i) { const float pr = __shfl_xor(x[i], 2); const float cs = rp[2 * i], sn = rp[2 * i + 1];
                        x[i] = (quarter & 1) ? (pr * sn + x[i] * cs) : (x[i] * cs - pr * sn); } }
                u32x4 o; o.x = cvt_pk_bf16(x[0], x[1]); o.y = cvt_pk_bf16(x[2], x[3]); o.z = cvt_pk_bf16(x[4], x[5]); o.w = cvt_pk_bf16(x[6], x[7]);
                *(u32x4*)(row0 + (size_t)k * INW + (pass == 0 ? C_GQ : C_GK) + 8 * lane) = o;
                if (pass == 1 && !lat) { float* so = a.out + O_SGK + ((size_t)((tok0 >> 8) * 4 + l) * 256 + t) * 128 + 8 * lane; *(f32x4*)so = (f32x4){x[0], x[1], x[2], x[3]}; *(f32x4*)(so + 4) = (f32x4){x[4], x[5], x[6], x[7]}; } }
        }
        { float u[6][8];
#pragma unroll
          for (int rr = 0; rr < 6; ++rr) { const int tt = t0 - 1 + rr;
              if (tt >= 0 && tt < L) { const bf16_t* p = row0 + (ptrdiff_t)(rr - 1) * INW; const u32x4 cw = *(const u32x4*)(p + C_CVC + c0), hw = *(const u32x4*)(p + C_CVH + c0);
                  u[rr][0] = bflo(cw.x) * bflo(hw.x); u[rr][1] = bfhi(cw.x) * bfhi(hw.x); u[rr][2] = bflo(cw.y) * bflo(hw.y); u[rr][3] = bfhi(cw.y) * bfhi(hw.y);
                  u[rr][4] = bflo(cw.z) * bflo(hw.z); u[rr][5] = bfhi(cw.z) * bfhi(hw.z); u[rr][6] = bflo(cw.w) * bflo(hw.w); u[rr][7] = bfhi(cw.w) * bfhi(hw.w); }
              else {
#pragma unroll
                  for (int i = 0; i < 8; ++i) u[rr][i] = 0.f; } }
          const float* cb = a.in[I_CONVB] + l * 512 + c0; const float* wk = a.in[I_CONVW] + (size_t)l * 3 * 512 + c0; float w0[8], w1[8], w2[8], bb[8];
#pragma unroll
          for (int i = 0; i < 8; ++i) { w0[i] = wk[i]; w1[i] = wk[512 + i]; w2[i] = wk[1024 + i]; bb[i] = cb[i]; }
#pragma unroll
          for (int k = 0; k < 4; ++k) { const u32x4 bw = *(const u32x4*)(row0 + (size_t)k * INW + C_CVB + c0); float y[8];
#pragma unroll
              for (int i = 0; i < 8; ++i) y[i] = bb[i] + w0[i] * u[k][i] + w1[i] * u[k + 1][i] + w2[i] * u[k + 2][i];
              u32x4 o; o.x = cvt_pk_bf16(bflo(bw.x) * y[0], bfhi(bw.x) * y[1]); o.y = cvt_pk_bf16(bflo(bw.y) * y[2], bfhi(bw.y) * y[3]); o.z = cvt_pk_bf16(bflo(bw.z) * y[4], bfhi(bw.z) * y[5]); o.w = cvt_pk_bf16(bflo(bw.w) * y[6], bfhi(bw.w) * y[7]);
              *(u32x4*)(BR + (size_t)(tok0 + k) * BRW + 1024 + c0) = o; } }
        { const int half = 1 << (lane >> 4); float sm[4][8], own[4][8];
#pragma unroll
          for (int k = 0; k < 4; ++k)
#pragma unroll
              for (int i = 0; i < 8; ++i) { sm[k][i] = 0.f; own[k][i] = 0.f; }
          for (int rr = t0 - half; rr < t0 + 3 + half; ++rr) { if (rr < 0 || rr >= L) continue;
              const u32x4 w = *(const u32x4*)(row0 + (ptrdiff_t)(rr - t0) * INW + C_PLU + c0);
              const float v[8] = {bflo(w.x), bfhi(w.x), bflo(w.y), bfhi(w.y), bflo(w.z), bfhi(w.z), bflo(w.w), bfhi(w.w)};
#pragma unroll
              for (int k = 0; k < 4; ++k) { const bool in = rr >= t0 + k - half && rr < t0 + k + half; const bool me = rr == t0 + k;
#pragma unroll
                  for (int i = 0; i < 8; ++i) { sm[k][i] += in ? v[i] : 0.f; own[k][i] = me ? v[i] : own[k][i]; } } }
#pragma unroll
          for (int k = 0; k < 4; ++k) { const int t = t0 + k; const float ic = 1.0f / (float)(min(t + half, L) - max(t - half, 0));
              u32x4 o; o.x = cvt_pk_bf16(sm[k][0] * ic - own[k][0], sm[k][1] * ic - own[k][1]); o.y = cvt_pk_bf16(sm[k][2] * ic - own[k][2], sm[k][3] * ic - own[k][3]);
              o.z = cvt_pk_bf16(sm[k][4] * ic - own[k][4], sm[k][5] * ic - own[k][5]); o.w = cvt_pk_bf16(sm[k][6] * ic - own[k][6], sm[k][7] * ic - own[k][7]);
              *(u32x4*)(BR + (size_t)(tok0 + k) * BRW + 1536 + c0) = o; } }
    }
}

__device__ __forceinline__ void ph_ln1(const Args& a, int l, LAS unsigned char* lds, int tid, int gw, int NGW, int lane) {
    LAS float* wrT = (LAS float*)lds;
    { const float* src = a.in[I_WR] + (size_t)l * 1024 * 16; for (int i = tid; i < 16384; i += 512) wrT[(i & 15) * 1024 + (i >> 4)] = src[i]; }
    __syncthreads();
    const float* mod = (const float*)(a.ws + WS_MOD); const bf16_t* V = (const bf16_t*)(a.ws + WS_V); unsigned char* H8 = a.ws + WS_H8;
    float* aff = (float*)(a.ws + WS_AFF); float* afft = (float*)(a.ws + WS_AFFT);
    const int s = lane & 15, r = lane >> 4;
    const float* gp = a.in[I_LN1G] + l * 1024 + 8 * s; const float* bp = a.in[I_LN1B] + l * 1024 + 8 * s;
    for (int t0 = gw * 4; t0 < NTOK; t0 += NGW * 4) {
        const int tok = t0 + r; const float* mp = mod + (size_t)(l * 9 + modrow_of_tok(tok)) * 6144 + 8 * s; const bf16_t* vr = V + (size_t)tok * D + 8 * s;
        bf16_t* xo = (bf16_t*)(a.ws + WS_XB) + (size_t)tok * D + 8 * s; unsigned char* ho = H8 + (size_t)tok * D + 8 * s;
        f32x4 v[16]; float s1 = 0.f;
#pragma unroll
        for (int c = 0; c < 8; ++c) { const u32x4 w = *(const u32x4*)(vr + 128 * c); v[2 * c] = (f32x4){h16lo(w.x), h16hi(w.x), h16lo(w.y), h16hi(w.y)}; v[2 * c + 1] = (f32x4){h16lo(w.z), h16hi(w.z), h16lo(w.w), h16hi(w.w)}; }
#pragma unroll
        for (int j = 0; j < 16; ++j) s1 += (v[j][0] + v[j][1]) + (v[j][2] + v[j][3]);
        const float mean = sum16(s1) * (1.f / D); float s2 = 0.f;
#pragma unroll
        for (int j = 0; j < 16; ++j) { v[j] = v[j] - mean; s2 += (v[j][0] * v[j][0] + v[j][1] * v[j][1]) + (v[j][2] * v[j][2] + v[j][3] * v[j][3]); }
        const float rstd = 1.0f / sqrtf(sum16(s2) * (1.f / D) + 1e-6f);
        float p[16];
#pragma unroll
        for (int e = 0; e < 16; ++e) p[e] = 0.f;
#pragma unroll
        for (int c = 0; c < 8; ++c) { f32x4 hh[2], xx[2];
#pragma unroll
            for (int h = 0; h < 2; ++h) { const int o = 128 * c + 4 * h; const f32x4 x1 = v[2 * c + h] * rstd * *(const f32x4*)(gp + o) + *(const f32x4*)(bp + o); xx[h] = x1;
                hh[h] = x1 * (1.0f + *(const f32x4*)(mp + 4 * 1024 + o)) + *(const f32x4*)(mp + 3 * 1024 + o); }
            { u32x4 w; w.x = cvt_pk_f16(xx[0][0], xx[0][1]); w.y = cvt_pk_f16(xx[0][2], xx[0][3]); w.z = cvt_pk_f16(xx[1][0], xx[1][1]); w.w = cvt_pk_f16(xx[1][2], xx[1][3]); *(u32x4*)(xo + 128 * c) = w; }
            { u32x2 w; w.x = cvt4_fp8(hh[0][0], hh[0][1], hh[0][2], hh[0][3]); w.y = cvt4_fp8(hh[1][0], hh[1][1], hh[1][2], hh[1][3]); *(u32x2*)(ho + 128 * c) = w; }
#pragma unroll
            for (int e = 0; e < 16; ++e) { const f32x4 w0 = *(const LAS f32x4*)(wrT + e * 1024 + 128 * c + 8 * s), w1 = *(const LAS f32x4*)(wrT + e * 1024 + 128 * c + 8 * s + 4);
                p[e] += (hh[0][0] * w0[0] + hh[0][1] * w0[1]) + (hh[0][2] * w0[2] + hh[0][3] * w0[3]) + (hh[1][0] * w1[0] + hh[1][1] * w1[1]) + (hh[1][2] * w1[2] + hh[1][3] * w1[3]); }
            asm volatile("" ::: "memory"); }
        float mx = -1e30f;
#pragma unroll
        for (int e = 0; e < 16; ++e) { p[e] = sum16(p[e]); mx = fmaxf(mx, p[e]); }
        float den = 0.f;
#pragma unroll
        for (int e = 0; e < 16; ++e) { p[e] = expf(p[e] - mx); den += p[e]; }
        float mine = 0.f;
#pragma unroll
        for (int e = 0; e < 16; ++e) mine = (s == e) ? p[e] / den : mine;
        aff[tok * 16 + s] = mine; afft[(size_t)s * NTOK + tok] = mine;
    }
}

__device__ __forceinline__ int block_excl_scan(int v, LAS int* sc, int tid, int& total) {
    const int lane = tid & 63, w = tid >> 6; int inc = v;
#pragma unroll
    for (int o = 1; o < 64; o <<= 1) { const int t = __shfl_up(inc, o); if (lane >= o) inc += t; }
    if (lane == 63) sc[w] = inc;
    __syncthreads();
    int off = 0, tot = 0;
#pragma unroll
    for (int i = 0; i < 8; ++i) { const int s = sc[i]; off += (i < w) ? s : 0; tot += s; }
    __syncthreads();
    total = tot; return off + inc - v;
}
__device__ __forceinline__ void ph_topk(const Args& a, LAS unsigned char* lds, int G, int bx, int tid) {
    LAS unsigned* keys = (LAS unsigned*)lds; LAS unsigned* hist = keys + 16384 + 512; LAS int* sc = (LAS int*)(hist + 4096); LAS unsigned* bc = (LAS unsigned*)(sc + 16);
    const float* afft = (const float*)(a.ws + WS_AFFT); int* slot = (int*)(a.ws + WS_SLOT); int* idx = (int*)(a.ws + WS_IDX);
    const int lane = tid & 63;
#define KIDX(j) ((j) + ((j) >> 5))
    for (int prob = bx; prob < 32; prob += G) {
        const bool lat = prob >= 16; const int e = prob & 15, n = lat ? NLAT : NCTX, cap = n >> 3, tbase = lat ? NCTX : 0, lbase = lat ? 16384 + e * 2048 : e * 1024;
        for (int i = tid; i < n; i += 512) keys[KIDX(i)] = __float_as_uint(afft[(size_t)e * NTOK + tbase + i]);
        unsigned prefix = 0u, mask = 0u; int krem = cap;
#pragma unroll 1
        for (int pass = 0; pass < 3; ++pass) { const int shift = pass == 0 ? 20 : pass == 1 ? 10 : 0, nbin = pass == 0 ? 4096 : 1024;
            for (int i = tid; i < nbin; i += 512) hist[i] = 0u;
            __syncthreads();
            for (int i = tid; i < n; i += 512) { const unsigned k = keys[KIDX(i)]; if ((k & mask) == prefix) atomicAdd((unsigned*)&hist[(k >> shift) & (unsigned)(nbin - 1)], 1u); }
            __syncthreads();
            if (tid < 64) { const int per = nbin >> 6; unsigned s = 0u;
                for (int b = 0; b < per; ++b) s += hist[per * lane + b];
                unsigned suf = s;
#pragma unroll
                for (int o = 1; o < 64; o <<= 1) { const unsigned t = __shfl_down(suf, o); if (lane + o < 64) suf += t; }
                unsigned cum = suf - s;
                if (cum < (unsigned)krem && cum + s >= (unsigned)krem) {
                    for (int b = per - 1; b >= 0; --b) { const unsigned c = hist[per * lane + b]; if (cum + c >= (unsigned)krem) { bc[0] = prefix | ((unsigned)(per * lane + b) << shift); bc[1] = (unsigned)krem - cum; break; } cum += c; } } }
            __syncthreads();
            prefix = bc[0]; krem = (int)bc[1]; mask |= (unsigned)(nbin - 1) << shift;
            __syncthreads();
        }
        const unsigned T = prefix; const int C = n >> 9, i0 = tid * C; int ceq = 0;
        for (int i = 0; i < C; ++i) ceq += (keys[KIDX(i0 + i)] == T) ? 1 : 0;
        int tot; int er = block_excl_scan(ceq, sc, tid, tot); int csel = 0; { int e2 = er;
            for (int i = 0; i < C; ++i) { const unsigned k = keys[KIDX(i0 + i)]; const bool sel = k > T || (k == T && e2 < krem); e2 += (k == T) ? 1 : 0; csel += sel ? 1 : 0; } }
        int so = block_excl_scan(csel, sc, tid, tot);
        for (int i = 0; i < C; ++i) { const unsigned k = keys[KIDX(i0 + i)]; const bool sel = k > T || (k == T && er < krem); er += (k == T) ? 1 : 0;
            keys[KIDX(i0 + i)] = sel ? (unsigned)so : 0xffffffffu; if (sel) { idx[lbase + so] = tbase + i0 + i; ++so; } }
        __syncthreads();
        for (int i = tid; i < n; i += 512) slot[(size_t)e * NTOK + tbase + i] = (int)keys[KIDX(i)];
        __syncthreads();
    }
#undef KIDX
}

__device__ __forceinline__ Args load_args() {
#if defined(__HIP_DEVICE_COMPILE__)
    const __attribute__((address_space(4))) unsigned char* p = (const __attribute__((address_space(4))) unsigned char*)__builtin_amdgcn_kernarg_segment_ptr(); asm volatile("" : "+s"(p));
    return *(const __attribute__((address_space(4))) Args*)p;
#else
    return Args{};
#endif
}
#define PH_VIEW() const Args a = load_args(); const int tid = opaque_v((int)threadIdx.x), lane = tid & 63, wave = __builtin_amdgcn_readfirstlane(tid >> 6); \
    const int G = opaque_s((int)gridDim.x), bx = opaque_s((int)blockIdx.x), gw = bx * 8 + wave, NGW = G * 8; LAS unsigned char* lds = (LAS unsigned char*)smem; (void)lane; (void)wave; (void)gw; (void)NGW; (void)lds; (void)tid
constexpr int N_PHASES = 2 + 10 * DEPTH;
#ifndef PH_MASK
#define PH_MASK 0xFFFF
#endif
#define PHON(j) (((PH_MASK) >> (j)) & 1)
#ifndef ATT_SHADOW
#define ATT_SHADOW 0
#endif
#ifndef REP_MASK
#define REP_MASK 0
#endif
#define NREP(j) (1 + (((REP_MASK) >> (j)) & 1))
__global__ void __launch_bounds__(512, 2) mk_fwd(Args a_) {
    extern __shared__ __attribute__((aligned(16))) unsigned char smem[];
    { volatile LAS unsigned* MISC = (volatile LAS unsigned*)((LAS unsigned char*)smem + MISC_OFF);
      if (threadIdx.x < 32) MISC[threadIdx.x] = 0u;
      __syncthreads();
      (void)xcd_barrier_post((unsigned*)(a_.ws + WS_CTL) + CW_BAR, MISC + 8); }
    const int lo = a_.ph_lo, hi = a_.ph_hi;
#define IN(k) (lo <= (k) && (k) < hi)
#define SEAM(k) do { if (IN(k) && IN((k) + 1)) { const Args sa = load_args(); XcdBarrier b; b.bar = (unsigned*)(sa.ws + WS_CTL) + CW_BAR; b.x = xb_xcc_id(); b.st = (volatile LAS unsigned*)((LAS unsigned char*)smem + MISC_OFF) + 8; xcd_barrier(b); } } while (0)
#define SEAMF() do { const Args sa = load_args(); XcdBarrier b; b.bar = (unsigned*)(sa.ws + WS_CTL) + CW_BAR; b.x = xb_xcc_id(); b.st = (volatile LAS unsigned*)((LAS unsigned char*)smem + MISC_OFF) + 8; xcd_barrier(b); } while (0)
    if (PHON(10) && IN(0)) for (int rep_ = 0; rep_ < NREP(10); ++rep_) { if (rep_) { SEAMF(); } { PH_VIEW(); ph_prologue(a, lds, G, bx, tid, wave, lane); } }
    SEAM(0);
    for (int l = 0; l < DEPTH; ++l) {
        const int pb = 1 + 10 * l;
        if (PHON(0) && IN(pb + 0)) { PH_VIEW(); ph_x(a, l, gw, NGW, lane); }
        SEAM(pb + 0);
        if (PHON(1) && IN(pb + 1)) for (int rep_ = 0; rep_ < NREP(1); ++rep_) { if (rep_) { SEAMF(); } { PH_VIEW(); { pg8::SchedLin S{G, bx, 96, 17, 1, (const char*)(a.ws + WS_H), (const char*)(a.ws + WS_WI) + (size_t)l * INW * 1024 * 2, 1024, 1024, 0, 0};
              pg8::EpiWin E{(bf16_t*)(a.ws + WS_BIG), a.out, l}; pg8::gemm_phase(lds, 1024, S, E); }
            { pg8::SchedLin S{G, bx, 96, 16, 1, (const char*)(a.ws + WS_H8), (const char*)(a.ws + WS_WI8) + (size_t)l * 4096 * 1024, 512, 512, 0, 0};
              pg8::EpiWinGate E{(bf16_t*)(a.ws + WS_BIG)}; pg8::gemm_phase(lds, 512, S, E); } } }
        SEAM(pb + 1);
        if (PHON(2) && IN(pb + 2)) { PH_VIEW(); ph_thin(a, l, gw, NGW, lane); }
        SEAM(pb + 2);
        if (PHON(3) && IN(pb + 3)) for (int rep_ = 0; rep_ < NREP(3); ++rep_) { if (rep_) { SEAMF(); } { PH_VIEW(); ph_attention<0>(a, l, lds, G, bx); if (ATT_SHADOW) ph_attention<ATT_SHADOW>(a, l, lds, G, bx); } }
        SEAM(pb + 3);
        if (PHON(4) && IN(pb + 4)) for (int rep_ = 0; rep_ < NREP(4); ++rep_) { if (rep_) { SEAMF(); } { PH_VIEW(); pg8::SchedLin S{G, bx, 96, 4, 4, (const char*)(a.ws + WS_BR), (const char*)(a.ws + WS_WBR) + (size_t)l * 4 * 1024 * 512 * 2, BRW, 512, 512 * 2, (size_t)1024 * 512 * 2};
            pg8::EpiBranch E{(const bf16_t*)(a.ws + WS_BIG), (bf16_t*)(a.ws + WS_MRG)}; pg8::gemm_phase(lds, 512, S, E); } }
        SEAM(pb + 4);
        if (PHON(5) && IN(pb + 5)) for (int rep_ = 0; rep_ < NREP(5); ++rep_) { if (rep_) { SEAMF(); } { PH_VIEW(); pg8::SchedLin S{G, bx, 96, 4, 1, (const char*)(a.ws + WS_MRG), (const char*)(a.ws + WS_WO) + (size_t)l * 1024 * 1024 * 2, 1024, 1024, 0, 0};
            pg8::EpiWout E{(const bf16_t*)(a.ws + WS_XB), (const float*)(a.ws + WS_MOD) + (size_t)l * 9 * 6144, (bf16_t*)(a.ws + WS_V)}; pg8::gemm_phase(lds, 1024, S, E); } }
        SEAM(pb + 5);
        if (PHON(6) && IN(pb + 6)) for (int rep_ = 0; rep_ < NREP(6); ++rep_) { if (rep_) { SEAMF(); } { PH_VIEW(); ph_ln1(a, l, lds, tid, gw, NGW, lane); } }
        SEAM(pb + 6);
        if (PHON(7) && IN(pb + 7)) for (int rep_ = 0; rep_ < NREP(7); ++rep_) { if (rep_) { SEAMF(); } { PH_VIEW(); ph_topk(a, lds, G, bx, tid); } }
        SEAM(pb + 7);
        if (PHON(8) && IN(pb + 8)) for (int rep_ = 0; rep_ < NREP(8); ++rep_) { if (rep_) { SEAMF(); } { PH_VIEW(); pg8::SchedGU S{G, bx, (const char*)(a.ws + WS_H8), (const char*)(a.ws + WS_WGU8) + (size_t)l * 16 * 2048 * 1024, (const int*)(a.ws + WS_IDX)};
            pg8::EpiGU E{a.ws + WS_HDN}; pg8::gemm_phase(lds, 512, S, E); } }
        SEAM(pb + 8);
        if (PHON(9) && IN(pb + 9)) for (int rep_ = 0; rep_ < NREP(9); ++rep_) { if (rep_) { SEAMF(); } { PH_VIEW(); pg8::SchedDown S{G, bx, (const char*)(a.ws + WS_HDN), (const char*)(a.ws + WS_WD8) + (size_t)l * 16 * 1024 * 1024};
            pg8::EpiDown E{(bf16_t*)(a.ws + WS_YE)}; pg8::gemm_phase(lds, 512, S, E); } }
        SEAM(pb + 9);
    }
    if (PHON(0) && IN(N_PHASES - 1)) { PH_VIEW(); ph_x(a, DEPTH, gw, NGW, lane); }
#undef IN
#undef SEAM
}

extern "C" void kernel_launch(void* const* d_in, const int* in_sizes, int n_in, void* d_out, int out_size, void* d_ws, size_t ws_size, hipStream_t stream) {
    static int grid = 0;
    if (grid == 0) {
        if (n_in != 28 || (size_t)out_size != O_END || ws_size < WS_END) { fprintf(stderr, "kernel_launch: unexpected problem (n_in %d, out %d, ws %zu); nothing launched\n", n_in, out_size, ws_size); grid = -1; return; }
        int dev = 0, cus = 0, per_cu = 0;
        if (hipGetDevice(&dev) != hipSuccess || hipDeviceGetAttribute(&cus, hipDeviceAttributeMultiprocessorCount, dev) != hipSuccess) { grid = -1; return; }
        if (hipFuncSetAttribute((const void*)mk_fwd, hipFuncAttributeMaxDynamicSharedMemorySize, LDS_BYTES) != hipSuccess) { fprintf(stderr, "kernel_launch: hipFuncSetAttribute failed\n"); grid = -1; return; }
        if (hipOccupancyMaxActiveBlocksPerMultiprocessor(&per_cu, (const void*)mk_fwd, 512, LDS_BYTES) != hipSuccess || per_cu < 1) { fprintf(stderr, "kernel_launch: occupancy query reports %d blocks per CU\n", per_cu); }
        (void)hipGetLastError();
        grid = cus;
    }
    if (grid < 0) return;
    (void)hipMemsetAsync((char*)d_ws + WS_CTL, 0, CTL_BYTES, stream);
    Args a{};
    for (int i = 0; i < 28; ++i) a.in[i] = (const float*)d_in[i];
    a.out = (float*)d_out; a.ws = (unsigned char*)d_ws;
#if MK_ONE_LAUNCH
    a.ph_lo = 0; a.ph_hi = N_PHASES;
    hipLaunchKernelGGL(mk_fwd, dim3(grid), dim3(512), LDS_BYTES, stream, a);
#else
    for (int p = 0; p < N_PHASES; ++p) { a.ph_lo = p; a.ph_hi = p + 1; hipLaunchKernelGGL(mk_fwd, dim3(grid), dim3(512), LDS_BYTES, stream, a); }
#endif
}
```

Before: 5.552 ms.

## Move branch GEMM, gates, and expert outputs to FP8/u8 storage

Branch activations (attention, conv, pool outputs) and branch weights are now stored as FP8, so the branch projection GEMM runs on the FP8 path with half the K bytes. Sigmoid gates are packed as u8 fixed-point, and expert down-projection outputs are written as scaled FP8 and decoded in the combine phase. The LN1 phase also stages gamma/beta in LDS and prefetches the modulation vectors one chunk ahead. All of this is meant to cut memory traffic and GEMM time, at the cost of lower numerical precision in gates, branch outputs and expert outputs.

```diff
diff --git a/kernel.hip b/kernel.hip
--- a/kernel.hip
+++ b/kernel.hip
@@ -45,6 +45,12 @@
 __device__ __forceinline__ float h16lo(unsigned w) { return (float)__builtin_bit_cast(h16x2, w)[0]; }
 __device__ __forceinline__ float h16hi(unsigned w) { return (float)__builtin_bit_cast(h16x2, w)[1]; }
 __device__ __forceinline__ unsigned cvt4_fp8(float a, float b, float c, float d) { int w = 0; w = __builtin_amdgcn_cvt_pk_fp8_f32(a, b, w, false); w = __builtin_amdgcn_cvt_pk_fp8_f32(c, d, w, true); return (unsigned)w; }
+typedef float f32x2_t __attribute__((ext_vector_type(2)));
+__device__ __forceinline__ void fp8x8_to_f32(u32x2 w, float (&o)[8]) { const f32x2_t a = __builtin_amdgcn_cvt_pk_f32_fp8((int)w.x, false), b = __builtin_amdgcn_cvt_pk_f32_fp8((int)w.x, true), c = __builtin_amdgcn_cvt_pk_f32_fp8((int)w.y, false), d = __builtin_amdgcn_cvt_pk_f32_fp8((int)w.y, true);
+    o[0] = a[0]; o[1] = a[1]; o[2] = b[0]; o[3] = b[1]; o[4] = c[0]; o[5] = c[1]; o[6] = d[0]; o[7] = d[1]; }
+__device__ __forceinline__ unsigned pack4_u8(float a, float b, float c, float d) { unsigned w = 0u; w = __builtin_amdgcn_cvt_pk_u8_f32(a, 0, w); w = __builtin_amdgcn_cvt_pk_u8_f32(b, 1, w); w = __builtin_amdgcn_cvt_pk_u8_f32(c, 2, w); w = __builtin_amdgcn_cvt_pk_u8_f32(d, 3, w); return w; }
+__device__ __forceinline__ void u8x8_to_f32(u32x2 w, float (&o)[8]) { o[0] = (float)(w.x & 0xffu); o[1] = (float)((w.x >> 8) & 0xffu); o[2] = (float)((w.x >> 16) & 0xffu); o[3] = (float)(w.x >> 24);
+    o[4] = (float)(w.y & 0xffu); o[5] = (float)((w.y >> 8) & 0xffu); o[6] = (float)((w.y >> 16) & 0xffu); o[7] = (float)(w.y >> 24); }
 constexpr float W8_SCALE = 64.0f;
 __device__ __forceinline__ float bflo(unsigned w) { return __uint_as_float(w << 16); }
 __device__ __forceinline__ float bfhi(unsigned w) { return __uint_as_float(w & 0xffff0000u); }
@@ -304,7 +310,7 @@
     __device__ __forceinline__ bool operator()(f32x4 (&acc)[2][2][4][2], const GUnit& u, int wr, int wc, int fr, int fq) const {
 #pragma unroll
         for (int bj = 0; bj < 2; ++bj) {
-            const int col = C_GATE + u.pn * BM + bj * HALF + wc * 32 + 8 * fq;
+            const int col = u.pn * BM + bj * HALF + wc * 32 + 8 * fq;
 #pragma unroll
             for (int ai = 0; ai < 2; ++ai)
 #pragma unroll
@@ -312,34 +318,32 @@
                     const size_t row = (size_t)u.pm * BM + ai * HALF + wr * 64 + m * 16 + fr;
                     f32x4 v0 = acc[ai][bj][m][0], v1 = acc[ai][bj][m][1];
 #pragma unroll
-                    for (int j = 0; j < 4; ++j) { v0[j] = fmaxf(sigmoidf_(v0[j]), 1e-30f); v1[j] = fmaxf(sigmoidf_(v1[j]), 1e-30f); }
-                    u32x4 w; w.x = cvt_pk_bf16(v0[0], v0[1]); w.y = cvt_pk_bf16(v0[2], v0[3]); w.z = cvt_pk_bf16(v1[0], v1[1]); w.w = cvt_pk_bf16(v1[2], v1[3]);
-                    *(u32x4*)(BIG + row * INW + col) = w;
+                    for (int j = 0; j < 4; ++j) { v0[j] = fmaxf(sigmoidf_(v0[j]) * 255.0f, 1.0f); v1[j] = fmaxf(sigmoidf_(v1[j]) * 255.0f, 1.0f); }
+                    u32x2 w; w.x = pack4_u8(v0[0], v0[1], v0[2], v0[3]); w.y = pack4_u8(v1[0], v1[1], v1[2], v1[3]);
+                    *(u32x2*)((unsigned char*)(BIG + row * INW + C_GATE) + col) = w;
                 }
         }
         return true;
     }
 };
 struct EpiBranch {
-    static constexpr bool PERM = true, FP8 = false; const bf16_t* BIG; bf16_t* MRG;
+    static constexpr bool PERM = true, FP8 = true; const bf16_t* BIG; bf16_t* MRG;
     __device__ __forceinline__ bool operator()(f32x4 (&acc)[2][2][4][2], const GUnit& u, int wr, int wc, int fr, int fq) const {
         const int nb = u.aux; const bool last = nb == 3; const int dofs = last ? 0 : 1024;
 #pragma unroll
         for (int ai = 0; ai < 2; ++ai) {
             const size_t row0 = (size_t)u.pm * BM + ai * HALF + wr * 64 + fr; const int col0 = u.pn * BM + wc * 32 + 8 * fq;
-            const bf16_t* gp = BIG + row0 * INW + C_GATE + nb * 1024 + col0;
+            const unsigned char* gp = (const unsigned char*)(BIG + row0 * INW + C_GATE) + nb * 1024 + col0;
 #pragma unroll
             for (int bj = 0; bj < 2; ++bj) {
-                u32x4 g0[4], g1[4];
-#pragma unroll
-                for (int m = 0; m < 4; ++m) { g0[m] = *(const u32x4*)(gp + (size_t)m * 16 * INW + bj * HALF); g1[m] = *(const u32x4*)(gp + (size_t)m * 16 * INW + bj * HALF + dofs); }
+                u32x2 g0[4], g1[4];
+#pragma unroll
+                for (int m = 0; m < 4; ++m) { g0[m] = *(const u32x2*)(gp + (size_t)m * 16 * INW * 2 + bj * HALF); g1[m] = *(const u32x2*)(gp + (size_t)m * 16 * INW * 2 + bj * HALF + dofs); }
 #pragma unroll
                 for (int m = 0; m < 4; ++m) {
-                    const u32x4 a = g0[m], b = g1[m];
-                    float s[8] = {bflo(a.x), bfhi(a.x), bflo(a.y), bfhi(a.y), bflo(a.z), bfhi(a.z), bflo(a.w), bfhi(a.w)};
-                    const float d[8] = {bflo(b.x), bfhi(b.x), bflo(b.y), bfhi(b.y), bflo(b.z), bfhi(b.z), bflo(b.w), bfhi(b.w)};
-#pragma unroll
-                    for (int j = 0; j < 8; ++j) s[j] = last ? s[j] : s[j] * __builtin_amdgcn_rcpf(d[j]);
+                    float s[8], d[8]; u8x8_to_f32(g0[m], s); u8x8_to_f32(g1[m], d);
+#pragma unroll
+                    for (int j = 0; j < 8; ++j) s[j] = last ? s[j] * (1.0f / 255.0f) : s[j] * __builtin_amdgcn_rcpf(d[j]);
                     f32x4 v0 = acc[ai][bj][m][0], v1 = acc[ai][bj][m][1];
 #pragma unroll
                     for (int j = 0; j < 4; ++j) { v0[j] *= s[j]; v1[j] *= s[4 + j]; }
@@ -394,22 +398,22 @@
     }
 };
 struct EpiDown {
-    static constexpr bool PERM = true, FP8 = true; bf16_t* YE;
+    static constexpr bool PERM = true, FP8 = true; unsigned char* YE8;
     __device__ __forceinline__ bool operator()(f32x4 (&acc)[2][2][4][2], const GUnit& u, int wr, int wc, int fr, int fq) const {
 #pragma unroll
         for (int ai = 0; ai < 2; ++ai)
 #pragma unroll
             for (int m = 0; m < 4; ++m) { const size_t row = (size_t)u.rowbase + ai * HALF + wr * 64 + m * 16 + fr;
 #pragma unroll
-                for (int bj = 0; bj < 2; ++bj) { const f32x4 v0 = acc[ai][bj][m][0], v1 = acc[ai][bj][m][1];
-                    u32x4 w; w.x = cvt_pk_bf16(v0[0], v0[1]); w.y = cvt_pk_bf16(v0[2], v0[3]); w.z = cvt_pk_bf16(v1[0], v1[1]); w.w = cvt_pk_bf16(v1[2], v1[3]);
-                    *(u32x4*)(YE + row * 1024 + u.pn * BM + bj * HALF + wc * 32 + 8 * fq) = w; } }
+                for (int bj = 0; bj < 2; ++bj) { const f32x4 v0 = acc[ai][bj][m][0] * 16.0f, v1 = acc[ai][bj][m][1] * 16.0f;
+                    u32x2 w; w.x = cvt4_fp8(v0[0], v0[1], v0[2], v0[3]); w.y = cvt4_fp8(v1[0], v1[1], v1[2], v1[3]);
+                    *(u32x2*)(YE8 + row * 1024 + u.pn * BM + bj * HALF + wc * 32 + 8 * fq) = w; } }
         return true;
     }
 };
 }
 
-struct AUnit { int opitch; const bf16_t* q; bf16_t* o; const bf16_t* k0; const bf16_t* v0; const bf16_t* k1; const bf16_t* v1; int pitch0, pitch1, nt0, nt1, na, qrow0, krow0; const float* rpb; };
+struct AUnit { int opitch; const bf16_t* q; unsigned char* o; const bf16_t* k0; const bf16_t* v0; const bf16_t* k1; const bf16_t* v1; int pitch0, pitch1, nt0, nt1, na, qrow0, krow0; const float* rpb; };
 constexpr int KP = 72;
 constexpr int VPB = 192;
 constexpr int ATT_KBUF = 64 * KP * 2, ATT_VBUF = 64 * VPB, ATT_K = 0, ATT_V = 2 * ATT_KBUF, ATT_RPB = ATT_V + 2 * ATT_VBUF;
@@ -501,11 +505,11 @@
         ATT_SYNC();
     }
     const float ltot = lrun + __shfl_xor(lrun, 32), inv = 1.0f / ltot;
-    bf16_t* op = u.o + (size_t)(wid * 32 + r32) * u.opitch + 4 * hh;
+    unsigned char* op = u.o + (size_t)(wid * 32 + r32) * u.opitch + 4 * hh;
 #pragma unroll
     for (int g = 0; g < 4; ++g) {
-        u32x2 w; w.x = cvt_pk_bf16(o0[4 * g] * inv, o0[4 * g + 1] * inv); w.y = cvt_pk_bf16(o0[4 * g + 2] * inv, o0[4 * g + 3] * inv); *(u32x2*)(op + 8 * g) = w;
-        u32x2 x; x.x = cvt_pk_bf16(o1[4 * g] * inv, o1[4 * g + 1] * inv); x.y = cvt_pk_bf16(o1[4 * g + 2] * inv, o1[4 * g + 3] * inv); *(u32x2*)(op + 32 + 8 * g) = x;
+        *(unsigned*)(op + 8 * g) = cvt4_fp8(o0[4 * g] * inv, o0[4 * g + 1] * inv, o0[4 * g + 2] * inv, o0[4 * g + 3] * inv);
+        *(unsigned*)(op + 32 + 8 * g) = cvt4_fp8(o1[4 * g] * inv, o1[4 * g + 1] * inv, o1[4 * g + 2] * inv, o1[4 * g + 3] * inv);
     }
 #undef ATT_LOAD
 #undef ATT_WRITE
@@ -514,7 +518,7 @@
 }
 
 template <int VAR> __device__ __forceinline__ void ph_attention(const Args& a, int l, LAS unsigned char* lds, int G, int bx) {
-    const bf16_t* BIG = (const bf16_t*)(a.ws + WS_BIG); bf16_t* BR = VAR ? (bf16_t*)(a.ws + WS_H) : (bf16_t*)(a.ws + WS_BR); const int BRW_ = VAR ? 1024 : BRW;
+    const bf16_t* BIG = (const bf16_t*)(a.ws + WS_BIG); unsigned char* BR = VAR ? a.ws + WS_H : a.ws + WS_BR; const int BRW_ = VAR ? 1024 : BRW;
     for (int i = 0;; ++i) {
         const int au = i * G + bx; if (au >= 1536) break;
         AUnit u; u.k1 = nullptr; u.v1 = nullptr; u.pitch1 = 0; u.nt1 = 0; u.na = 0; u.qrow0 = 0; u.krow0 = 0; u.rpb = nullptr; u.pitch0 = INW;
@@ -600,7 +604,7 @@
             const int l = it / LAYER_ITEMS; int r = it - l * LAYER_ITEMS;
             if (r < NI_WINB) { transpose_item(a.in[I_WIN] + (size_t)l * 1024 * INW, 1024, INW, (bf16_t*)(a.ws + WS_WI) + (size_t)l * INW * 1024, 0, scr, r, lane, false, C_GATE); continue; } r -= NI_WINB;
             if (r < NI_WIN8) { transpose_item(a.in[I_WIN] + (size_t)l * 1024 * INW + C_GATE, 1024, INW, a.ws + WS_WI8 + (size_t)l * 4096 * 1024, 0, scr, r, lane, true, 4096); continue; } r -= NI_WIN8;
-            if (r < NI_BR) { const int n = r >> 8; transpose_item(a.in[I_WBR] + (size_t)(l * 4 + n) * 512 * 1024, 512, 1024, (bf16_t*)(a.ws + WS_WBR) + (size_t)(l * 4 + n) * 1024 * 512, 0, scr, r & 255, lane); continue; } r -= NI_BR;
+            if (r < NI_BR) { const int n = r >> 8; transpose_item(a.in[I_WBR] + (size_t)(l * 4 + n) * 512 * 1024, 512, 1024, a.ws + WS_WBR + (size_t)(l * 4 + n) * 1024 * 512, 0, scr, r & 255, lane, true); continue; } r -= NI_BR;
             if (r < NI_WO) { transpose_item(a.in[I_WOUT] + (size_t)l * 1024 * 1024, 1024, 1024, (bf16_t*)(a.ws + WS_WO) + (size_t)l * 1024 * 1024, 0, scr, r, lane); continue; } r -= NI_WO;
             const int which = r / NI_E; r -= which * NI_E; const int e = r >> 9; r &= 511; const size_t le = (size_t)(l * 16 + e);
             if (which == 0) transpose_item(a.in[I_WG] + le * 1048576, 1024, 1024, a.ws + WS_WGU8 + le * 2097152, 1, scr, r, lane, true);
@@ -619,10 +623,10 @@
             for (int j = 0; j < 128; ++j) { const float wv = wb[(size_t)j * 1024] * ps[j];
 #pragma unroll
                 for (int ci = 0; ci < 32; ++ci) acc[ci] += scr[ci * 128 + j] * wv; }
-            bf16_t* o = (bf16_t*)(a.ws + WS_WBR) + ((size_t)(l * 4 + 3) * 1024 + d0 + lane) * 512 + g * 128 + c0;
-#pragma unroll
-            for (int q = 0; q < 4; ++q) { u32x4 w; w.x = cvt_pk_bf16(acc[8 * q], acc[8 * q + 1]); w.y = cvt_pk_bf16(acc[8 * q + 2], acc[8 * q + 3]); w.z = cvt_pk_bf16(acc[8 * q + 4], acc[8 * q + 5]); w.w = cvt_pk_bf16(acc[8 * q + 6], acc[8 * q + 7]);
-                *(u32x4*)(o + 8 * q) = w; }
+            unsigned char* o = a.ws + WS_WBR + ((size_t)(l * 4 + 3) * 1024 + d0 + lane) * 512 + g * 128 + c0;
+#pragma unroll
+            for (int q = 0; q < 4; ++q) { u32x2 w; w.x = cvt4_fp8(acc[8 * q] * W8_SCALE, acc[8 * q + 1] * W8_SCALE, acc[8 * q + 2] * W8_SCALE, acc[8 * q + 3] * W8_SCALE); w.y = cvt4_fp8(acc[8 * q + 4] * W8_SCALE, acc[8 * q + 5] * W8_SCALE, acc[8 * q + 6] * W8_SCALE, acc[8 * q + 7] * W8_SCALE);
+                *(u32x2*)(o + 8 * q) = w; }
             LDS_WAIT();
         } else {
             int r = it - NT_ITEMS - NF_ITEMS; const float* src; bf16_t* dst;
@@ -641,7 +645,7 @@
 __device__ __forceinline__ float sum32(float v) { v = sum16(v); v += __shfl_xor(v, 16); return v; }
 __device__ __forceinline__ void ph_x(const Args& a, int l, int gw, int NGW, int lane) {
     const float* mod = (const float*)(a.ws + WS_MOD); bf16_t* H = (bf16_t*)(a.ws + WS_H);
-    const int* slot = (const int*)(a.ws + WS_SLOT); const float* aff = (const float*)(a.ws + WS_AFF); const bf16_t* YE = (const bf16_t*)(a.ws + WS_YE);
+    const int* slot = (const int*)(a.ws + WS_SLOT); const float* aff = (const float*)(a.ws + WS_AFF); const unsigned char* YE = a.ws + WS_YE;
     const int s = lane & 31, r = lane >> 5;
     for (int t0 = gw * 2; t0 < NTOK; t0 += NGW * 2) {
         const int tok = t0 + r, mr = modrow_of_tok(tok); float* xo = a.out + (size_t)tok * D + 8 * s; bf16_t* xb = (bf16_t*)(a.ws + WS_XB) + (size_t)tok * D + 8 * s; f32x4 x[8];
@@ -659,12 +663,12 @@
             const int ebase = tok < NCTX ? 0 : 16384, ecap = tok < NCTX ? 1024 : 2048;
             while (__any(m != 0u)) {
                 const bool valid = m != 0u; const int e = valid ? __builtin_ctz(m) : 0; m &= m - 1u;
-                const int si = __shfl(sl, (lane & 32) + e); const float g = valid ? __shfl(af, (lane & 32) + e) : 0.f;
-                const bf16_t* yr = YE + (size_t)(ebase + e * ecap + (valid ? si : 0)) * D + 8 * s;
-#pragma unroll
-                for (int c = 0; c < 4; ++c) { const u32x4 w = *(const u32x4*)(yr + 256 * c);
-                    acc[2 * c][0] += g * bflo(w.x); acc[2 * c][1] += g * bfhi(w.x); acc[2 * c][2] += g * bflo(w.y); acc[2 * c][3] += g * bfhi(w.y);
-                    acc[2 * c + 1][0] += g * bflo(w.z); acc[2 * c + 1][1] += g * bfhi(w.z); acc[2 * c + 1][2] += g * bflo(w.w); acc[2 * c + 1][3] += g * bfhi(w.w); }
+                const int si = __shfl(sl, (lane & 32) + e); const float g = valid ? __shfl(af, (lane & 32) + e) * (1.0f / 16.0f) : 0.f;
+                const unsigned char* yr = YE + (size_t)(ebase + e * ecap + (valid ? si : 0)) * D + 8 * s;
+#pragma unroll
+                for (int c = 0; c < 4; ++c) { const u32x2 w = *(const u32x2*)(yr + 256 * c); float y8[8]; fp8x8_to_f32(w, y8);
+                    acc[2 * c][0] += g * y8[0]; acc[2 * c][1] += g * y8[1]; acc[2 * c][2] += g * y8[2]; acc[2 * c][3] += g * y8[3];
+                    acc[2 * c + 1][0] += g * y8[4]; acc[2 * c + 1][1] += g * y8[5]; acc[2 * c + 1][2] += g * y8[6]; acc[2 * c + 1][3] += g * y8[7]; }
             }
             const float* mp = mod + (size_t)((l - 1) * 9 + mr) * 6144 + 5 * 1024 + 8 * s; float s1 = 0.f;
 #pragma unroll
@@ -698,7 +702,7 @@
 }
 
 __device__ __forceinline__ void ph_thin(const Args& a, int l, int gw, int NGW, int lane) {
-    bf16_t* BIG = (bf16_t*)(a.ws + WS_BIG); bf16_t* BR = (bf16_t*)(a.ws + WS_BR); const float* rope = (const float*)(a.ws + WS_ROPE);
+    bf16_t* BIG = (bf16_t*)(a.ws + WS_BIG); unsigned char* BR = a.ws + WS_BR; const float* rope = (const float*)(a.ws + WS_ROPE);
     const int sub = lane & 7, quarter = sub >> 1, c0 = 8 * lane;
     for (int q = gw; q < NTOK / 4; q += NGW) {
         const int tok0 = 4 * q; const bool lat = tok0 >= NCTX; const int t0 = lat ? ((tok0 - NCTX) & 2047) : (tok0 & 255), L = lat ? 2048 : 256;
@@ -746,8 +750,8 @@
           for (int k = 0; k < 4; ++k) { const u32x4 bw = *(const u32x4*)(row0 + (size_t)k * INW + C_CVB + c0); float y[8];
 #pragma unroll
               for (int i = 0; i < 8; ++i) y[i] = bb[i] + w0[i] * u[k][i] + w1[i] * u[k + 1][i] + w2[i] * u[k + 2][i];
-              u32x4 o; o.x = cvt_pk_bf16(bflo(bw.x) * y[0], bfhi(bw.x) * y[1]); o.y = cvt_pk_bf16(bflo(bw.y) * y[2], bfhi(bw.y) * y[3]); o.z = cvt_pk_bf16(bflo(bw.z) * y[4], bfhi(bw.z) * y[5]); o.w = cvt_pk_bf16(bflo(bw.w) * y[6], bfhi(bw.w) * y[7]);
-              *(u32x4*)(BR + (size_t)(tok0 + k) * BRW + 1024 + c0) = o; } }
+              u32x2 o; o.x = cvt4_fp8(bflo(bw.x) * y[0], bfhi(bw.x) * y[1], bflo(bw.y) * y[2], bfhi(bw.y) * y[3]); o.y = cvt4_fp8(bflo(bw.z) * y[4], bfhi(bw.z) * y[5], bflo(bw.w) * y[6], bfhi(bw.w) * y[7]);
+              *(u32x2*)(BR + (size_t)(tok0 + k) * BRW + 1024 + c0) = o; } }
         { const int half = 1 << (lane >> 4); float sm[4][8], own[4][8];
 #pragma unroll
           for (int k = 0; k < 4; ++k)
@@ -762,20 +766,22 @@
                   for (int i = 0; i < 8; ++i) { sm[k][i] += in ? v[i] : 0.f; own[k][i] = me ? v[i] : own[k][i]; } } }
 #pragma unroll
           for (int k = 0; k < 4; ++k) { const int t = t0 + k; const float ic = 1.0f / (float)(min(t + half, L) - max(t - half, 0));
-              u32x4 o; o.x = cvt_pk_bf16(sm[k][0] * ic - own[k][0], sm[k][1] * ic - own[k][1]); o.y = cvt_pk_bf16(sm[k][2] * ic - own[k][2], sm[k][3] * ic - own[k][3]);
-              o.z = cvt_pk_bf16(sm[k][4] * ic - own[k][4], sm[k][5] * ic - own[k][5]); o.w = cvt_pk_bf16(sm[k][6] * ic - own[k][6], sm[k][7] * ic - own[k][7]);
-              *(u32x4*)(BR + (size_t)(tok0 + k) * BRW + 1536 + c0) = o; } }
+              u32x2 o; o.x = cvt4_fp8(sm[k][0] * ic - own[k][0], sm[k][1] * ic - own[k][1], sm[k][2] * ic - own[k][2], sm[k][3] * ic - own[k][3]);
+              o.y = cvt4_fp8(sm[k][4] * ic - own[k][4], sm[k][5] * ic - own[k][5], sm[k][6] * ic - own[k][6], sm[k][7] * ic - own[k][7]);
+              *(u32x2*)(BR + (size_t)(tok0 + k) * BRW + 1536 + c0) = o; } }
     }
 }
 
 __device__ __forceinline__ void ph_ln1(const Args& a, int l, LAS unsigned char* lds, int tid, int gw, int NGW, int lane) {
     LAS float* wrT = (LAS float*)lds;
-    { const float* src = a.in[I_WR] + (size_t)l * 1024 * 16; for (int i = tid; i < 16384; i += 512) wrT[(i & 15) * 1024 + (i >> 4)] = src[i]; }
+    LAS float* gS = wrT + 16384; LAS float* bS = gS + 1024;
+    { const float* src = a.in[I_WR] + (size_t)l * 1024 * 16; for (int i = tid; i < 16384; i += 512) wrT[(i & 15) * 1024 + (i >> 4)] = src[i];
+      for (int i = tid; i < 1024; i += 512) { gS[i] = a.in[I_LN1G][l * 1024 + i]; bS[i] = a.in[I_LN1B][l * 1024 + i]; } }
     __syncthreads();
     const float* mod = (const float*)(a.ws + WS_MOD); const bf16_t* V = (const bf16_t*)(a.ws + WS_V); unsigned char* H8 = a.ws + WS_H8;
     float* aff = (float*)(a.ws + WS_AFF); float* afft = (float*)(a.ws + WS_AFFT);
     const int s = lane & 15, r = lane >> 4;
-    const float* gp = a.in[I_LN1G] + l * 1024 + 8 * s; const float* bp = a.in[I_LN1B] + l * 1024 + 8 * s;
+    const LAS float* gp = gS + 8 * s; const LAS float* bp = bS + 8 * s;
     for (int t0 = gw * 4; t0 < NTOK; t0 += NGW * 4) {
         const int tok = t0 + r; const float* mp = mod + (size_t)(l * 9 + modrow_of_tok(tok)) * 6144 + 8 * s; const bf16_t* vr = V + (size_t)tok * D + 8 * s;
         bf16_t* xo = (bf16_t*)(a.ws + WS_XB) + (size_t)tok * D + 8 * s; unsigned char* ho = H8 + (size_t)tok * D + 8 * s;
@@ -791,17 +797,24 @@
         float p[16];
 #pragma unroll
         for (int e = 0; e < 16; ++e) p[e] = 0.f;
-#pragma unroll
-        for (int c = 0; c < 8; ++c) { f32x4 hh[2], xx[2];
-#pragma unroll
-            for (int h = 0; h < 2; ++h) { const int o = 128 * c + 4 * h; const f32x4 x1 = v[2 * c + h] * rstd * *(const f32x4*)(gp + o) + *(const f32x4*)(bp + o); xx[h] = x1;
-                hh[h] = x1 * (1.0f + *(const f32x4*)(mp + 4 * 1024 + o)) + *(const f32x4*)(mp + 3 * 1024 + o); }
+        f32x4 msc[2], msh[2];
+#pragma unroll
+        for (int h = 0; h < 2; ++h) { msc[h] = *(const f32x4*)(mp + 4 * 1024 + 4 * h); msh[h] = *(const f32x4*)(mp + 3 * 1024 + 4 * h); }
+#pragma unroll
+        for (int c = 0; c < 8; ++c) { f32x4 hh[2], xx[2], nsc[2], nsh[2];
+#pragma unroll
+            for (int h = 0; h < 2; ++h) { const int o = 128 * (c < 7 ? c + 1 : c) + 4 * h; nsc[h] = *(const f32x4*)(mp + 4 * 1024 + o); nsh[h] = *(const f32x4*)(mp + 3 * 1024 + o); }
+#pragma unroll
+            for (int h = 0; h < 2; ++h) { const int o = 128 * c + 4 * h; const f32x4 x1 = v[2 * c + h] * rstd * *(const LAS f32x4*)(gp + o) + *(const LAS f32x4*)(bp + o); xx[h] = x1;
+                hh[h] = x1 * (1.0f + msc[h]) + msh[h]; }
             { u32x4 w; w.x = cvt_pk_f16(xx[0][0], xx[0][1]); w.y = cvt_pk_f16(xx[0][2], xx[0][3]); w.z = cvt_pk_f16(xx[1][0], xx[1][1]); w.w = cvt_pk_f16(xx[1][2], xx[1][3]); *(u32x4*)(xo + 128 * c) = w; }
             { u32x2 w; w.x = cvt4_fp8(hh[0][0], hh[0][1], hh[0][2], hh[0][3]); w.y = cvt4_fp8(hh[1][0], hh[1][1], hh[1][2], hh[1][3]); *(u32x2*)(ho + 128 * c) = w; }
 #pragma unroll
             for (int e = 0; e < 16; ++e) { const f32x4 w0 = *(const LAS f32x4*)(wrT + e * 1024 + 128 * c + 8 * s), w1 = *(const LAS f32x4*)(wrT + e * 1024 + 128 * c + 8 * s + 4);
                 p[e] += (hh[0][0] * w0[0] + hh[0][1] * w0[1]) + (hh[0][2] * w0[2] + hh[0][3] * w0[3]) + (hh[1][0] * w1[0] + hh[1][1] * w1[1]) + (hh[1][2] * w1[2] + hh[1][3] * w1[3]); }
-            asm volatile("" ::: "memory"); }
+            asm volatile("" ::: "memory");
+#pragma unroll
+            for (int h = 0; h < 2; ++h) { msc[h] = nsc[h]; msh[h] = nsh[h]; } }
         float mx = -1e30f;
 #pragma unroll
         for (int e = 0; e < 16; ++e) { p[e] = sum16(p[e]); mx = fmaxf(mx, p[e]); }
@@ -915,8 +928,8 @@
         SEAM(pb + 2);
         if (PHON(3) && IN(pb + 3)) for (int rep_ = 0; rep_ < NREP(3); ++rep_) { if (rep_) { SEAMF(); } { PH_VIEW(); ph_attention<0>(a, l, lds, G, bx); if (ATT_SHADOW) ph_attention<ATT_SHADOW>(a, l, lds, G, bx); } }
         SEAM(pb + 3);
-        if (PHON(4) && IN(pb + 4)) for (int rep_ = 0; rep_ < NREP(4); ++rep_) { if (rep_) { SEAMF(); } { PH_VIEW(); pg8::SchedLin S{G, bx, 96, 4, 4, (const char*)(a.ws + WS_BR), (const char*)(a.ws + WS_WBR) + (size_t)l * 4 * 1024 * 512 * 2, BRW, 512, 512 * 2, (size_t)1024 * 512 * 2};
-            pg8::EpiBranch E{(const bf16_t*)(a.ws + WS_BIG), (bf16_t*)(a.ws + WS_MRG)}; pg8::gemm_phase(lds, 512, S, E); } }
+        if (PHON(4) && IN(pb + 4)) for (int rep_ = 0; rep_ < NREP(4); ++rep_) { if (rep_) { SEAMF(); } { PH_VIEW(); pg8::SchedLin S{G, bx, 96, 4, 4, (const char*)(a.ws + WS_BR), (const char*)(a.ws + WS_WBR) + (size_t)l * 4 * 1024 * 512, BRW / 2, 256, 512, (size_t)1024 * 512};
+            pg8::EpiBranch E{(const bf16_t*)(a.ws + WS_BIG), (bf16_t*)(a.ws + WS_MRG)}; pg8::gemm_phase(lds, 256, S, E); } }
         SEAM(pb + 4);
         if (PHON(5) && IN(pb + 5)) for (int rep_ = 0; rep_ < NREP(5); ++rep_) { if (rep_) { SEAMF(); } { PH_VIEW(); pg8::SchedLin S{G, bx, 96, 4, 1, (const char*)(a.ws + WS_MRG), (const char*)(a.ws + WS_WO) + (size_t)l * 1024 * 1024 * 2, 1024, 1024, 0, 0};
             pg8::EpiWout E{(const bf16_t*)(a.ws + WS_XB), (const float*)(a.ws + WS_MOD) + (size_t)l * 9 * 6144, (bf16_t*)(a.ws + WS_V)}; pg8::gemm_phase(lds, 1024, S, E); } }
@@ -929,7 +942,7 @@
             pg8::EpiGU E{a.ws + WS_HDN}; pg8::gemm_phase(lds, 512, S, E); } }
         SEAM(pb + 8);
         if (PHON(9) && IN(pb + 9)) for (int rep_ = 0; rep_ < NREP(9); ++rep_) { if (rep_) { SEAMF(); } { PH_VIEW(); pg8::SchedDown S{G, bx, (const char*)(a.ws + WS_HDN), (const char*)(a.ws + WS_WD8) + (size_t)l * 16 * 1024 * 1024};
-            pg8::EpiDown E{(bf16_t*)(a.ws + WS_YE)}; pg8::gemm_phase(lds, 512, S, E); } }
+            pg8::EpiDown E{a.ws + WS_YE}; pg8::gemm_phase(lds, 512, S, E); } }
         SEAM(pb + 9);
     }
     if (PHON(0) && IN(N_PHASES - 1)) { PH_VIEW(); ph_x(a, DEPTH, gw, NGW, lane); }
```

After: 5.132 ms. 7.6% less time.
